# Optimization experiments

Hardware: AMD Instinct MI355X
Metric: run time of the kernel (lower is better)

The kernel has to match this reference:

```python
"""Two layers of a hybrid causal decoder trunk (gated-DeltaNet branch || chunked gMLP branch,
sigmoid-gated merge, sandwich RMSNorm, SwiGLU FFN), run for a prompt group and a sample group
that share the same weights.

Inputs:
  x_prompt    (BATCH, SEQ, D_MODEL)           new sequences, positions 0..SEQ-1
  x_sample    (DEC_BATCH, DEC_SEQ, D_MODEL)   new tokens at positions PAST_LEN..PAST_LEN+DEC_SEQ-1
  state_delta (DEPTH, DEC_BATCH, N_HEADS_A, HEAD_DK, HEAD_DV)  gated-delta recurrent matrices
  state_conv  (DEPTH, DEC_BATCH, CONV_W-1, D_CONV)              last pre-conv q/k/v rows
  + per-layer weights stacked on a leading DEPTH axis.
Outputs (tuple):
  y_prompt            (BATCH, SEQ, D_MODEL)
  y_sample            (DEC_BATCH, DEC_SEQ, D_MODEL)
  state_delta_prompt  (DEPTH, BATCH, N_HEADS_A, HEAD_DK, HEAD_DV)
  state_conv_prompt   (DEPTH, BATCH, CONV_W-1, D_CONV)
  chunk_v_prompt      (DEPTH, BATCH, SEQ - MLP_CHUNK*((SEQ-1)//MLP_CHUNK), D_B)   normalised v rows of last chunk
  state_delta_sample  (DEPTH, DEC_BATCH, N_HEADS_A, HEAD_DK, HEAD_DV)
  state_conv_sample   (DEPTH, DEC_BATCH, CONV_W-1, D_CONV)
  chunk_v_sample      (DEPTH, DEC_BATCH, DEC_SEQ, D_B)   normalised v rows of the new chunk
"""
import jax, jax.numpy as jnp
from jax import lax

D_MODEL = 1024
BATCH = 8
SEQ = 2048
DEPTH = 2
DEC_BATCH = 128
DEC_SEQ = 8

N_HEADS_A = 8
HEAD_DK = 128
HEAD_DV = 128
D_QK = N_HEADS_A * HEAD_DK
D_VA = N_HEADS_A * HEAD_DV
D_CONV = 2 * D_QK + D_VA
CONV_W = 4
DELTA_CHUNK = 64
MLP_CHUNK = 128
N_GROUPS_B = 8
D_B = 1024
GROUP_DIM_B = D_B // N_GROUPS_B
D_FF = ((8 * D_MODEL // 3 + 255) // 256) * 256
SPLIT_POINTS = (D_CONV,
                D_CONV + D_VA,
                D_CONV + D_VA + N_HEADS_A,
                D_CONV + D_VA + 2 * N_HEADS_A,
                D_CONV + D_VA + 2 * N_HEADS_A + 2 * D_B)
D_IN = D_CONV + D_VA + 2 * N_HEADS_A + 2 * D_B + 2 * D_MODEL


def rms_norm(x, w, eps=1e-6):
    xf = x.astype(jnp.float32)
    y = xf * lax.rsqrt(jnp.mean(jnp.square(xf), axis=-1, keepdims=True) + eps)
    return (y * w.astype(jnp.float32)).astype(x.dtype)


def layer_norm(x, w, b, eps=1e-5):
    xf = x.astype(jnp.float32)
    xc = xf - jnp.mean(xf, axis=-1, keepdims=True)
    var = jnp.mean(jnp.square(xc), axis=-1, keepdims=True)
    return (xc * lax.rsqrt(var + eps) * w.astype(jnp.float32) + b.astype(jnp.float32)).astype(x.dtype)


def l2_normalize(x, eps=1e-6):
    xf = x.astype(jnp.float32)
    return xf * lax.rsqrt(jnp.sum(jnp.square(xf), axis=-1, keepdims=True) + eps)


def causal_short_conv(x, buf, w):
    """Depthwise causal conv of width CONV_W with SiLU. x (N,T,C), buf (N,CONV_W-1,C), w (CONV_W,C)."""
    t = x.shape[1]
    xp = jnp.concatenate([buf.astype(x.dtype), x], axis=1)
    y = sum(w[i] * xp[:, i:i + t] for i in range(CONV_W))
    return jax.nn.silu(y), xp[:, -(CONV_W - 1):]


def gated_delta_chunked(q, k, v, g, beta, s0):
    """Chunked (WY) form of the per-token gated delta rule
    S_t = exp(g_t) (I - beta_t k_t k_t^T) S_{t-1} + beta_t k_t v_t^T,  o_t = S_t^T q_t.
    q,k (N,T,H,DK) unit-norm, v (N,T,H,DV), g,beta (N,T,H), s0 (N,H,DK,DV); all float32.
    Padding rows have k=v=0, beta=0, g=0 and leave the state unchanged."""
    n, t, h, dk = q.shape
    dv = v.shape[-1]
    c = min(DELTA_CHUNK, t)
    pad = (-t) % c
    n_c = (t + pad) // c

    def prep(arr):
        arr = jnp.pad(arr, [(0, 0), (0, pad)] + [(0, 0)] * (arr.ndim - 2))
        arr = arr.reshape((n, n_c, c, h) + arr.shape[3:])
        return jnp.swapaxes(jnp.swapaxes(arr, 0, 1), 2, 3)

    q = prep(q * HEAD_DK ** -0.5)
    k = prep(k)
    v = prep(v)
    g = prep(g)
    beta = prep(beta)
    gc = jnp.cumsum(g, axis=-1)
    idx = jnp.arange(c)
    causal = idx[:, None] >= idx[None, :]
    strict = idx[:, None] > idx[None, :]
    decay = jnp.exp(jnp.where(causal, gc[..., :, None] - gc[..., None, :], -jnp.inf))
    k_beta = k * beta[..., None]
    a_mat = jnp.where(strict, jnp.einsum('mnhik,mnhjk->mnhij', k_beta, k) * decay, 0.0)
    rhs = jnp.concatenate([v * beta[..., None], k_beta * jnp.exp(gc)[..., None]], axis=-1)
    sol = lax.linalg.triangular_solve(a_mat + jnp.eye(c, dtype=jnp.float32), rhs,
                                      left_side=True, lower=True, unit_diagonal=True)
    u, w = sol[..., :dv], sol[..., dv:]
    qk = jnp.einsum('mnhik,mnhjk->mnhij', q, k) * decay

    def step(s, inp):
        q_c, k_c, u_c, w_c, g_c, qk_c = inp
        v_new = u_c - jnp.einsum('nhck,nhkv->nhcv', w_c, s)
        o_c = (jnp.einsum('nhck,nhkv->nhcv', q_c * jnp.exp(g_c)[..., None], s)
               + jnp.einsum('nhij,nhjv->nhiv', qk_c, v_new))
        g_last = g_c[..., -1:]
        s = (s * jnp.exp(g_last)[..., None]
             + jnp.einsum('nhck,nhcv->nhkv', k_c * jnp.exp(g_last - g_c)[..., None], v_new))
        return s, o_c

    s_final, o = lax.scan(step, s0, (q, k, u, w, gc, qk))
    o = jnp.swapaxes(jnp.swapaxes(o, 2, 3), 0, 1).reshape(n, n_c * c, h, dv)[:, :t]
    return o, s_final


def delta_branch(qkv, z, a, b, conv_buf, s0, conv_w, a_log, dt_bias, norm_w):
    n, t, _ = qkv.shape
    qkv_c, new_buf = causal_short_conv(qkv, conv_buf, conv_w)
    q, k, v = jnp.split(qkv_c, [D_QK, 2 * D_QK], axis=-1)
    q = l2_normalize(q.reshape(n, t, N_HEADS_A, HEAD_DK))
    k = l2_normalize(k.reshape(n, t, N_HEADS_A, HEAD_DK))
    v = v.reshape(n, t, N_HEADS_A, HEAD_DV).astype(jnp.float32)
    g = -jnp.exp(a_log.astype(jnp.float32)) * jax.nn.softplus(a.astype(jnp.float32) + dt_bias.astype(jnp.float32))
    beta = jax.nn.sigmoid(b.astype(jnp.float32))
    o, s_new = gated_delta_chunked(q, k, v, g, beta, s0.astype(jnp.float32))
    o = rms_norm(o, norm_w) * jax.nn.silu(z.reshape(n, t, N_HEADS_A, HEAD_DV).astype(jnp.float32))
    return o.reshape(n, t, D_VA).astype(qkv.dtype), new_buf, s_new.astype(s0.dtype)


def chunk_mlp_branch(uv, ln_w, ln_b, w_spatial, b_spatial):
    """gMLP spatial gating inside 128-aligned chunks: u * (tril(W_s[g]) v + b[g]) per channel group."""
    n, t, _ = uv.shape
    u, v = jnp.split(jax.nn.gelu(uv, approximate=False), 2, axis=-1)
    v = layer_norm(v, ln_w, ln_b)
    c = min(MLP_CHUNK, t)
    pad = (-t) % c
    n_c = (t + pad) // c
    vc = jnp.pad(v, [(0, 0), (0, pad), (0, 0)]).reshape(n, n_c, c, N_GROUPS_B, GROUP_DIM_B)
    idx = jnp.arange(c)
    ws = jnp.where(idx[:, None] >= idx[None, :], w_spatial[:, :c, :c], 0.0)
    mixed = (jnp.einsum('gij,nmjgd->nmigd', ws, vc)
             + jnp.swapaxes(b_spatial[:, :c], 0, 1)[:, :, None])
    mixed = mixed.reshape(n, n_c * c, D_B)[:, :t]
    last_start = ((t - 1) // MLP_CHUNK) * MLP_CHUNK
    return u * mixed, v[:, last_start:]


def trunk_layer(x, conv_buf, s0, norm_pre_mix, w_in, conv_w, a_log, dt_bias, delta_norm_w,
                sgu_ln_w, sgu_ln_b, w_spatial, b_spatial, w_proj_a, w_proj_b, w_out,
                norm_post_mix, norm_pre_ffn, w_ffn_in, w_ffn_out, norm_post_ffn):
    h = rms_norm(x, norm_pre_mix)
    proj = jnp.einsum('btd,de->bte', h, w_in)
    qkv, z, a, b, uv, gates = jnp.split(proj, SPLIT_POINTS, axis=-1)
    o_a, new_buf, s_new = delta_branch(qkv, z, a, b, conv_buf, s0, conv_w, a_log, dt_bias, delta_norm_w)
    o_b, v_rows = chunk_mlp_branch(uv, sgu_ln_w, sgu_ln_b, w_spatial, b_spatial)
    g_a, g_b = jnp.split(gates, 2, axis=-1)
    merged = (jax.nn.sigmoid(g_a) * jnp.einsum('bte,ed->btd', o_a, w_proj_a)
              + jax.nn.sigmoid(g_b) * jnp.einsum('bte,ed->btd', o_b, w_proj_b))
    x = x + rms_norm(jnp.einsum('btd,de->bte', merged, w_out), norm_post_mix)
    h = rms_norm(x, norm_pre_ffn)
    gate, up = jnp.split(jnp.einsum('btd,df->btf', h, w_ffn_in), 2, axis=-1)
    x = x + rms_norm(jnp.einsum('btf,fd->btd', jax.nn.silu(gate) * up, w_ffn_out), norm_post_ffn)
    return x, s_new, new_buf, v_rows


def setup_inputs(seed: int = 0) -> dict:
    key = jax.random.key(seed)
    ks = jax.random.split(key, 24)
    f32 = jnp.float32

    def nrm(k, shape, scale):
        return jax.random.normal(k, shape, f32) * scale

    def gain(k, shape):
        return 1.0 + 0.05 * jax.random.normal(k, shape, f32)

    dt = jax.random.uniform(ks[8], (DEPTH, N_HEADS_A), f32, 0.001, 0.1)
    return {
        "x_prompt": nrm(ks[0], (BATCH, SEQ, D_MODEL), 1.0),
        "x_sample": nrm(ks[1], (DEC_BATCH, DEC_SEQ, D_MODEL), 1.0),
        "state_delta": nrm(ks[2], (DEPTH, DEC_BATCH, N_HEADS_A, HEAD_DK, HEAD_DV), 0.1),
        "state_conv": nrm(ks[3], (DEPTH, DEC_BATCH, CONV_W - 1, D_CONV), 1.0),
        "norm_pre_mix": gain(ks[4], (DEPTH, D_MODEL)),
        "w_in": nrm(ks[5], (DEPTH, D_MODEL, D_IN), D_MODEL ** -0.5),
        "conv_w": nrm(ks[6], (DEPTH, CONV_W, D_CONV), CONV_W ** -0.5),
        "a_log": jnp.log(jax.random.uniform(ks[7], (DEPTH, N_HEADS_A), f32, 1.0, 16.0)),
        "dt_bias": jnp.log(jnp.expm1(dt)),
        "delta_norm_w": gain(ks[9], (DEPTH, HEAD_DV)),
        "sgu_ln_w": gain(ks[10], (DEPTH, D_B)),
        "sgu_ln_b": nrm(ks[11], (DEPTH, D_B), 0.02),
        "w_spatial": nrm(ks[12], (DEPTH, N_GROUPS_B, MLP_CHUNK, MLP_CHUNK), MLP_CHUNK ** -0.5),
        "b_spatial": 1.0 + 0.1 * jax.random.normal(ks[13], (DEPTH, N_GROUPS_B, MLP_CHUNK), f32),
        "w_proj_a": nrm(ks[14], (DEPTH, D_VA, D_MODEL), D_VA ** -0.5),
        "w_proj_b": nrm(ks[15], (DEPTH, D_B, D_MODEL), D_B ** -0.5),
        "w_out": nrm(ks[16], (DEPTH, D_MODEL, D_MODEL), D_MODEL ** -0.5),
        "norm_post_mix": gain(ks[17], (DEPTH, D_MODEL)),
        "norm_pre_ffn": gain(ks[18], (DEPTH, D_MODEL)),
        "w_ffn_in": nrm(ks[19], (DEPTH, D_MODEL, 2 * D_FF), D_MODEL ** -0.5),
        "w_ffn_out": nrm(ks[20], (DEPTH, D_FF, D_MODEL), D_FF ** -0.5),
        "norm_post_ffn": gain(ks[21], (DEPTH, D_MODEL)),
    }


def reference(x_prompt, x_sample, state_delta, state_conv, norm_pre_mix, w_in, conv_w, a_log,
              dt_bias, delta_norm_w, sgu_ln_w, sgu_ln_b, w_spatial, b_spatial, w_proj_a, w_proj_b,
              w_out, norm_post_mix, norm_pre_ffn, w_ffn_in, w_ffn_out, norm_post_ffn):
    y_p, y_s = x_prompt, x_sample
    conv0 = jnp.zeros((BATCH, CONV_W - 1, D_CONV), x_prompt.dtype)
    s_zero = jnp.zeros((BATCH, N_HEADS_A, HEAD_DK, HEAD_DV), state_delta.dtype)
    sd_p, sc_p, cv_p, sd_s, sc_s, cv_s = [], [], [], [], [], []
    for l in range(DEPTH):
        p = dict(norm_pre_mix=norm_pre_mix[l], w_in=w_in[l], conv_w=conv_w[l], a_log=a_log[l],
                 dt_bias=dt_bias[l], delta_norm_w=delta_norm_w[l], sgu_ln_w=sgu_ln_w[l],
                 sgu_ln_b=sgu_ln_b[l], w_spatial=w_spatial[l], b_spatial=b_spatial[l],
                 w_proj_a=w_proj_a[l], w_proj_b=w_proj_b[l], w_out=w_out[l],
                 norm_post_mix=norm_post_mix[l], norm_pre_ffn=norm_pre_ffn[l],
                 w_ffn_in=w_ffn_in[l], w_ffn_out=w_ffn_out[l], norm_post_ffn=norm_post_ffn[l])
        y_p, s_new, buf_new, v_rows = trunk_layer(y_p, conv0, s_zero, **p)
        sd_p.append(s_new)
        sc_p.append(buf_new)
        cv_p.append(v_rows)
        y_s, s_new, buf_new, v_rows = trunk_layer(y_s, state_conv[l], state_delta[l], **p)
        sd_s.append(s_new)
        sc_s.append(buf_new)
        cv_s.append(v_rows)
    return (y_p, y_s, jnp.stack(sd_p), jnp.stack(sc_p), jnp.stack(cv_p),
            jnp.stack(sd_s), jnp.stack(sc_s), jnp.stack(cv_s))
```

## Files before the change

### kernel.hip

```cpp
#include <hip/hip_runtime.h>
#include <hip/hip_cooperative_groups.h>
#include <cstdio>
#include <cstdint>
namespace cg = cooperative_groups;

#ifndef MK_ONE_LAUNCH
#define MK_ONE_LAUNCH 1
#endif

constexpr int NWAVES = 8;
constexpr int DM = 1024, NB = 8, SEQ = 2048, DEPTH = 2, NS = 128, TS_ = 8, NH = 8, HD = 128, DCONV = 3072, DB = 1024, DFF = 2816, DIN = 8208;
constexpr int TP = NB * SEQ, TSM = NS * TS_, TT = TP + TSM;
constexpr size_t O_YP = 0, O_YS = (size_t)TP * DM, O_SDP = O_YS + (size_t)TSM * DM, O_SCP = O_SDP + (size_t)DEPTH * NB * NH * HD * HD,
                 O_CVP = O_SCP + (size_t)DEPTH * NB * 3 * DCONV, O_SDS = O_CVP + (size_t)DEPTH * NB * 128 * DB, O_SCS = O_SDS + (size_t)DEPTH * NS * NH * HD * HD,
                 O_CVS = O_SCS + (size_t)DEPTH * NS * 3 * DCONV, O_END = O_CVS + (size_t)DEPTH * NS * TS_ * DB;
constexpr size_t MiB = 1u << 20;
constexpr int LD_OAB = 2112, LD_PAB = 2112;
constexpr size_t WS_CTL = 0, WS_AB = 1 * MiB, WS_RSTD = 3 * MiB, WS_EG = 3 * MiB + 512 * 1024, WS_W = 4 * MiB, W_LAYER = 41 * MiB;
constexpr size_t W_IN = 0, W_PAB = 17 * MiB, W_OUT = 21 * MiB + 256 * 1024, W_FIN = 23 * MiB + 512 * 1024, W_FOUT = 35 * MiB + 256 * 1024, W_SP = 40 * MiB + 768 * 1024;
constexpr size_t WS_A = 86 * MiB, WS_C = 188 * MiB, WS_D = 222 * MiB, WS_E = 290 * MiB, WS_REC = 358 * MiB, WS_QKVS = 502 * MiB, WS_END = 508 * MiB;
constexpr size_t WS_QKVRAW = WS_A, WS_ORAW = WS_A, WS_H = WS_A, WS_Z = WS_C, WS_MERGED = WS_C, WS_UV = WS_D, WS_Y = WS_D, WS_GT = WS_E,
                 WS_XB = WS_REC, WS_OAB = WS_A;
constexpr int REC_BYTES = 73728, R_WN = 0, R_QG = 16384, R_KGT = 32768, R_QK = 49152, R_U = 57344, REC_FRAG_BYTES = 57344;
constexpr int LDS_BYTES = 163840;

namespace pg8 {
#define PG8_LAS __attribute__((address_space(3)))
typedef unsigned short bf16_t;
typedef short bf16x8 __attribute__((ext_vector_type(8)));
typedef float f32x4 __attribute__((ext_vector_type(4)));
typedef unsigned u32x4 __attribute__((ext_vector_type(4)));
constexpr int BM = 256, BK = 64, HALF = 128, HTB = HALF * BK * 2, STAGE_BYTES = 8 * HTB, NXCD = 8, WGM = 8;

__host__ __device__ __forceinline__ int lds_byte(int r, int c) { const int st = (r >> 4) * 2 + (c >> 5), rr = r & 15, cc = c & 31, ob = rr * 64 + cc * 2; return st * 1024 + (ob ^ (((ob >> 9) & 1) << 5)); }
__host__ __device__ __forceinline__ void stage_rc(int b, int& R, int& C) { const int st = b / 1024, sb = b % 1024, swz = sb ^ (((sb >> 9) & 1) << 5); R = (st >> 1) * 16 + swz / 64; C = (st & 1) * 32 + (swz % 64) / 2; }
__host__ __device__ __forceinline__ int perm32(int rho) { const int n = rho >> 4, i = rho & 15; return 8 * (i >> 2) + 4 * n + (i & 3); }

struct Unit { int pm, pn, qm; };
struct Gemm { const bf16_t* A; const bf16_t* Bt; int M, N, K, lda, ldb; };

struct StaticOrder {
    int nM, nN, nwg, G, c, pmaj;
    __host__ __device__ void init(int M, int N, int G_, int c_) { nM = M / BM; nN = N / BM; nwg = nM * nN; G = G_; c = c_; pmaj = 0; }
    __host__ __device__ bool next(int i, Unit& u) const {
        if (pmaj) {
            if (i > 0 || c >= 256) return false; const int x = c & 7, slot = c >> 3; u.pm = (slot >> 2) * 8 + x; u.pn = slot & 3; u.qm = 15; return true; }
        long L = (long)i * G + c; u.qm = 15;
        { const int full = nwg / G, rem = nwg - full * G;
          if (rem > 0 && i == full) {
              if (4 * rem <= G) { if (c >= 4 * rem) return false; L = (long)full * G + (c >> 2); u.qm = 1 << (c & 3); }
              else if (2 * rem <= G) { if (c >= 2 * rem) return false; L = (long)full * G + (c >> 1); u.qm = (c & 1) ? 12 : 3; } } }
        if (L >= nwg) return false;
        int wgid = (int)L; { const int q = nwg / NXCD, r = nwg % NXCD, xcd = wgid % NXCD, off = wgid / NXCD; wgid = (xcd < r ? xcd * (q + 1) : r * (q + 1) + (xcd - r) * q) + off; }
        const int nig = WGM * nN, gid = wgid / nig, fm = gid * WGM, gsz = (nM - fm) < WGM ? (nM - fm) : WGM;
        u.pm = fm + ((wgid % nig) % gsz); u.pn = (wgid % nig) / gsz; return true;
    }
    __device__ __forceinline__ void a_ready(const Unit&) const {}
    __device__ __forceinline__ void done(const Unit&) const {}
};

__device__ __forceinline__ unsigned cvt_pk_bf16(float lo, float hi) { unsigned r; asm volatile("v_cvt_pk_bf16_f32 %0, %1, %2" : "=v"(r) : "v"(lo), "v"(hi)); return r; }
typedef float f32x2 __attribute__((ext_vector_type(2)));
__device__ __forceinline__ f32x2 gelu_pk(f32x2 v) {
    const f32x2 av = __builtin_elementwise_abs(v), d = av * 0.2316418882f + 1.0f;
    f32x2 t; t.x = __builtin_amdgcn_rcpf(d.x); t.y = __builtin_amdgcn_rcpf(d.y);
    f32x2 q = t * 0.5307027145f + (-0.7265760135f); q = q * t + 0.7107068705f; q = q * t + (-0.142248368f); q = q * t + 0.127414796f; q = q * t;
    const f32x2 s = (v * v) * (-0.72134752044f);
    f32x2 e; e.x = __builtin_amdgcn_exp2f(s.x); e.y = __builtin_amdgcn_exp2f(s.y);
    const f32x2 m = v * (q * e), r = v - m;
    f32x2 o; o.x = v.x < 0.f ? m.x : r.x; o.y = v.y < 0.f ? m.y : r.y; return o;
}
__device__ __forceinline__ float sigm(float x) { return __builtin_amdgcn_rcpf(1.0f + __expf(-x)); }
__device__ __forceinline__ float bf2f(unsigned short u) { return __uint_as_float((unsigned)u << 16); }


struct EpiProj {
    static constexpr bool PERM = true, AFTER_DRAIN = false; static constexpr int MID_T = 0;
    unsigned char* ws;
    __device__ __forceinline__ void mid(f32x4 (&acc)[2][2][4][2], const Unit& u, int wr, int wc, int fr, int fq) const {}
    __device__ __forceinline__ void operator()(const f32x4 (&acc)[2][2][4][2], const Unit& u, int wr, int wc, int fr, int fq) const {
        const int row0 = u.pm * BM + wr * 64 + fr; const int pn = u.pn;
        bf16_t* base; int ld, colt; bool act = false;
        if (pn < 12) { base = (bf16_t*)(ws + WS_QKVRAW); ld = 3072; colt = pn * BM; }
        else if (pn < 16) { base = (bf16_t*)(ws + WS_Z); ld = 1024; colt = (pn - 12) * BM; }
        else if (pn < 24) { base = (bf16_t*)(ws + WS_UV); ld = 2048; colt = (pn - 16) * BM; act = true; }
        else { base = (bf16_t*)(ws + WS_GT); ld = 2048; colt = (pn - 24) * BM; }
        const int col0 = colt + wc * 32 + 8 * fq;
#pragma unroll
        for (int ai = 0; ai < 2; ++ai)
#pragma unroll
            for (int m = 0; m < 4; ++m) { if (!((u.qm >> (2 * ai)) & 3)) continue; const int row = row0 + ai * HALF + m * 16; bf16_t* rowp = base + (size_t)row * ld + col0;
#pragma unroll
                for (int bj = 0; bj < 2; ++bj) { if (!((u.qm >> (2 * ai + bj)) & 1)) continue; f32x4 v0 = acc[ai][bj][m][0], v1 = acc[ai][bj][m][1];
                    if (act) { f32x2 a = gelu_pk((f32x2){v0[0], v0[1]}), b = gelu_pk((f32x2){v0[2], v0[3]}), c = gelu_pk((f32x2){v1[0], v1[1]}), d = gelu_pk((f32x2){v1[2], v1[3]});
                        v0 = (f32x4){a.x, a.y, b.x, b.y}; v1 = (f32x4){c.x, c.y, d.x, d.y}; }
                    u32x4 w; w.x = cvt_pk_bf16(v0[0], v0[1]); w.y = cvt_pk_bf16(v0[2], v0[3]); w.z = cvt_pk_bf16(v1[0], v1[1]); w.w = cvt_pk_bf16(v1[2], v1[3]);
                    *(u32x4*)(rowp + bj * HALF) = w; } }
    }
};
struct EpiMerge {
    static constexpr bool PERM = true, AFTER_DRAIN = false; static constexpr int MID_T = 16;
    unsigned char* ws;
    __device__ __forceinline__ void mid(f32x4 (&acc)[2][2][4][2], const Unit& u, int wr, int wc, int fr, int fq) const {
        int row0 = u.pm * BM + wr * 64 + fr, col0 = u.pn * BM + wc * 32 + 8 * fq;
        asm volatile("" : "+v"(row0), "+v"(col0));
        const bf16_t* GT = (const bf16_t*)(ws + WS_GT);
#pragma unroll
        for (int ai = 0; ai < 2; ++ai) {
            u32x4 ga[4][2], gb[4][2];
#pragma unroll
            for (int m = 0; m < 4; ++m) { const bf16_t* gp = GT + (size_t)(row0 + ai * HALF + m * 16) * 2048 + col0;
#pragma unroll
                for (int bj = 0; bj < 2; ++bj) { ga[m][bj] = *(const u32x4*)(gp + bj * HALF); gb[m][bj] = *(const u32x4*)(gp + 1024 + bj * HALF); } }
#pragma unroll
            for (int m = 0; m < 4; ++m)
#pragma unroll
                for (int bj = 0; bj < 2; ++bj)
#pragma unroll
                    for (int n = 0; n < 2; ++n)
#pragma unroll
                        for (int e = 0; e < 4; ++e) { const unsigned wa = ga[m][bj][n * 2 + (e >> 1)], wb = gb[m][bj][n * 2 + (e >> 1)];
                            const float a = (e & 1) ? __uint_as_float(wa & 0xffff0000u) : __uint_as_float(wa << 16), b = (e & 1) ? __uint_as_float(wb & 0xffff0000u) : __uint_as_float(wb << 16);
                            acc[ai][bj][m][n][e] *= (1.0f + __expf(-b)) * __builtin_amdgcn_rcpf(1.0f + __expf(-a)); }
            asm volatile("" ::: "memory");
        }
    }
    __device__ __forceinline__ void operator()(const f32x4 (&acc)[2][2][4][2], const Unit& u, int wr, int wc, int fr, int fq) const {
        const int row0 = u.pm * BM + wr * 64 + fr, col0 = u.pn * BM + wc * 32 + 8 * fq; const bf16_t* GT = (const bf16_t*)(ws + WS_GT); bf16_t* O = (bf16_t*)(ws + WS_MERGED);
#pragma unroll
        for (int ai = 0; ai < 2; ++ai) {
            u32x4 gb[4][2];
#pragma unroll
            for (int m = 0; m < 4; ++m)
#pragma unroll
                for (int bj = 0; bj < 2; ++bj) gb[m][bj] = *(const u32x4*)(GT + (size_t)(row0 + ai * HALF + m * 16) * 2048 + 1024 + col0 + bj * HALF);
#pragma unroll
            for (int m = 0; m < 4; ++m) { const int row = row0 + ai * HALF + m * 16; bf16_t* rowp = O + (size_t)row * 1024 + col0;
#pragma unroll
                for (int bj = 0; bj < 2; ++bj) { float o[8];
#pragma unroll
                    for (int n = 0; n < 2; ++n)
#pragma unroll
                        for (int e = 0; e < 4; ++e) { const unsigned wb = gb[m][bj][n * 2 + (e >> 1)]; const float b = (e & 1) ? __uint_as_float(wb & 0xffff0000u) : __uint_as_float(wb << 16);
                            o[n * 4 + e] = acc[ai][bj][m][n][e] * sigm(b); }
                    u32x4 w; w.x = cvt_pk_bf16(o[0], o[1]); w.y = cvt_pk_bf16(o[2], o[3]); w.z = cvt_pk_bf16(o[4], o[5]); w.w = cvt_pk_bf16(o[6], o[7]);
                    *(u32x4*)(rowp + bj * HALF) = w; } }
        }
    }
};
struct EpiF32 {
    static constexpr bool PERM = true, AFTER_DRAIN = false; static constexpr int MID_T = 0;
    unsigned char* ws;
    __device__ __forceinline__ void mid(f32x4 (&acc)[2][2][4][2], const Unit& u, int wr, int wc, int fr, int fq) const {}
    __device__ __forceinline__ void operator()(const f32x4 (&acc)[2][2][4][2], const Unit& u, int wr, int wc, int fr, int fq) const {
        const int row0 = u.pm * BM + wr * 64 + fr, col0 = u.pn * BM + wc * 32 + 8 * fq; bf16_t* Y = (bf16_t*)(ws + WS_Y); constexpr int ldc = DM;
#pragma unroll
        for (int ai = 0; ai < 2; ++ai)
#pragma unroll
            for (int m = 0; m < 4; ++m) { if (!((u.qm >> (2 * ai)) & 3)) continue; bf16_t* rowp = Y + (size_t)(row0 + ai * HALF + m * 16) * ldc + col0;
#pragma unroll
                for (int bj = 0; bj < 2; ++bj) { if (!((u.qm >> (2 * ai + bj)) & 1)) continue; const f32x4 v0 = acc[ai][bj][m][0], v1 = acc[ai][bj][m][1];
                    u32x4 w; w.x = cvt_pk_bf16(v0[0], v0[1]); w.y = cvt_pk_bf16(v0[2], v0[3]); w.z = cvt_pk_bf16(v1[0], v1[1]); w.w = cvt_pk_bf16(v1[2], v1[3]);
                    *(u32x4*)(rowp + bj * HALF) = w; } }
    }
};
struct EpiSwiglu {
    static constexpr bool PERM = true, AFTER_DRAIN = false; static constexpr int MID_T = 0;
    unsigned char* ws;
    __device__ __forceinline__ void mid(f32x4 (&acc)[2][2][4][2], const Unit& u, int wr, int wc, int fr, int fq) const {}
    __device__ __forceinline__ void operator()(const f32x4 (&acc)[2][2][4][2], const Unit& u, int wr, int wc, int fr, int fq) const {
        const int row0 = u.pm * BM + wr * 64 + fr, col0 = u.pn * HALF + wc * 32 + 8 * fq; bf16_t* Hh = (bf16_t*)(ws + WS_H); constexpr int ldh = DFF;
#pragma unroll
        for (int ai = 0; ai < 2; ++ai)
#pragma unroll
            for (int m = 0; m < 4; ++m) { if (!((u.qm >> (2 * ai)) & 3)) continue; const int row = row0 + ai * HALF + m * 16; float o[8];
#pragma unroll
                for (int n = 0; n < 2; ++n)
#pragma unroll
                    for (int e = 0; e < 4; ++e) { const float g = acc[ai][0][m][n][e], up = acc[ai][1][m][n][e]; o[n * 4 + e] = g * sigm(g) * up; }
                u32x4 w; w.x = cvt_pk_bf16(o[0], o[1]); w.y = cvt_pk_bf16(o[2], o[3]); w.z = cvt_pk_bf16(o[4], o[5]); w.w = cvt_pk_bf16(o[6], o[7]);
                *(u32x4*)(Hh + (size_t)row * ldh + col0) = w; }
    }
};

struct EpiAny {
    static constexpr bool PERM = true, AFTER_DRAIN = false; static constexpr int MID_T = 1;
    int kind, mid_t;
    unsigned char* ws;
    __device__ __forceinline__ void mid(f32x4 (&acc)[2][2][4][2], const Unit& u, int wr, int wc, int fr, int fq) const { EpiMerge{ws}.mid(acc, u, wr, wc, fr, fq); }
    __device__ __forceinline__ void operator()(const f32x4 (&acc)[2][2][4][2], const Unit& u, int wr, int wc, int fr, int fq) const {
        if (kind == 0) EpiProj{ws}(acc, u, wr, wc, fr, fq); else if (kind == 1) EpiMerge{ws}(acc, u, wr, wc, fr, fq); else if (kind == 2) EpiF32{ws}(acc, u, wr, wc, fr, fq); else EpiSwiglu{ws}(acc, u, wr, wc, fr, fq);
    }
};

template <class Epi, class Sched, bool ALIGN_EPI = false, bool SP2 = false>
__device__ __forceinline__ void gemm_phase(PG8_LAS unsigned char* lds, const Gemm g, const Sched& S, const Epi& E) {
    int tid_ = threadIdx.x; asm volatile("" : "+v"(tid_));
    const int tid = tid_, wid = __builtin_amdgcn_readfirstlane(tid >> 6), lane = tid & 63, wr = wid >> 2, wc = wid & 3, fr = lane & 15, fq = lane >> 4;
    const int K = g.K, nt = K / BK;
    unsigned voffA[2], voffB[2];
#pragma unroll
    for (int i = 0; i < 2; ++i) { int R, C; stage_rc(tid * 16 + i * 8192, R, C); const int Rb = Epi::PERM ? ((R & ~31) + perm32(R & 31)) : R;
        voffA[i] = (unsigned)(R * g.lda + C) * 2u; voffB[i] = (unsigned)(Rb * g.ldb + C) * 2u; }
    const size_t kstep = (size_t)(BK * 2);
    const size_t hstepA = (size_t)HALF * g.lda * 2, hstepB = (size_t)HALF * g.ldb * 2;
    const size_t tstepA = 2 * hstepA, tstepB = 2 * hstepB;
    const unsigned ldsw = (unsigned)wid * 1024u;
    const int aoff = lds_byte(wr * 64 + fr, fq * 8), boff = lds_byte(wc * 32 + fr, fq * 8);
#define PG8_SA(b, h) (((b) * 2 + (h)) * HTB)
#define PG8_SB(b, h) ((4 + (b) * 2 + (h)) * HTB)
#define PG8_STAGE(bufoff, gbase, voff) do { _Pragma("unroll") for (int _i = 0; _i < 2; ++_i) \
        __builtin_amdgcn_global_load_lds((const unsigned*)((const char*)(gbase) + (voff)[_i]), (PG8_LAS unsigned*)(lds + (bufoff) + ldsw + _i * 8192), 16, 0, 0); } while (0)
#define PG8_LDA(dst, b, h) do { _Pragma("unroll") for (int m = 0; m < 4; ++m) _Pragma("unroll") for (int k = 0; k < 2; ++k) dst[m][k] = *(const PG8_LAS bf16x8*)(lds + PG8_SA(b, h) + aoff + m * 2048 + k * 1024); } while (0)
#define PG8_LDB(dst, b, h) do { _Pragma("unroll") for (int n = 0; n < 2; ++n) _Pragma("unroll") for (int k = 0; k < 2; ++k) dst[n][k] = *(const PG8_LAS bf16x8*)(lds + PG8_SB(b, h) + boff + n * 2048 + k * 1024); } while (0)
#define PG8_MMA(ai, bj, At, Bt) do { __builtin_amdgcn_s_setprio(1); _Pragma("unroll") for (int m = 0; m < 4; ++m) _Pragma("unroll") for (int n = 0; n < 2; ++n) _Pragma("unroll") for (int k = 0; k < 2; ++k) \
        acc[ai][bj][m][n] = __builtin_amdgcn_mfma_f32_16x16x32_bf16(Bt[n][k], At[m][k], acc[ai][bj][m][n], 0, 0, 0); __builtin_amdgcn_s_setprio(0); } while (0)
#define PG8_WAIT_V(n) asm volatile("s_waitcnt vmcnt(" #n ")" ::: "memory")
#define PG8_WAIT_L(n) asm volatile("s_waitcnt lgkmcnt(" #n ")" ::: "memory")
#define PG8_BAR __builtin_amdgcn_s_barrier()
#define PG8_SCHED __builtin_amdgcn_sched_barrier(0)
    Unit cur, nxt; int ui = 0;
    if (!S.next(0, cur)) return;
    f32x4 acc[2][2][4][2];
#pragma unroll
    for (int a = 0; a < 2; ++a)
#pragma unroll
        for (int b = 0; b < 2; ++b)
#pragma unroll
            for (int m = 0; m < 4; ++m)
#pragma unroll
                for (int n = 0; n < 2; ++n) acc[a][b][m][n] = (f32x4){0.f, 0.f, 0.f, 0.f};
    bf16x8 At[4][2], B0[2][2], B1[2][2];
    const char* cA = (const char*)g.A + (size_t)cur.pm * tstepA; const char* cB = (const char*)g.Bt + (size_t)cur.pn * tstepB;
    S.a_ready(cur);
    if constexpr (SP2) {
        PG8_STAGE(PG8_SB(0, 0), cB, voffB); PG8_STAGE(PG8_SB(0, 1), cB + hstepB, voffB); PG8_STAGE(PG8_SA(0, 0), cA, voffA); PG8_STAGE(PG8_SA(0, 1), cA + hstepA, voffA);
        if (wr == 1) PG8_BAR;
        PG8_WAIT_V(2); PG8_BAR;
        PG8_STAGE(PG8_SB(1, 0), cB + kstep, voffB); PG8_STAGE(PG8_SA(1, 0), cA + kstep, voffA); PG8_STAGE(PG8_SB(1, 1), cB + hstepB + kstep, voffB);
        PG8_WAIT_V(6); PG8_BAR;
    } else {
        PG8_STAGE(PG8_SB(0, 0), cB, voffB); PG8_STAGE(PG8_SA(0, 0), cA, voffA); PG8_STAGE(PG8_SB(0, 1), cB + hstepB, voffB); PG8_STAGE(PG8_SA(0, 1), cA + hstepA, voffA);
        if (wr == 1) PG8_BAR;
        PG8_WAIT_V(4); PG8_BAR;
        PG8_STAGE(PG8_SB(1, 0), cB + kstep, voffB); PG8_STAGE(PG8_SA(1, 0), cA + kstep, voffA); PG8_STAGE(PG8_SB(1, 1), cB + hstepB + kstep, voffB);
        PG8_WAIT_V(6); PG8_BAR;
    }
    for (;;) {
        const bool has_next = S.next(ui + 1, nxt);
        const char* nA = has_next ? (const char*)g.A + (size_t)nxt.pm * tstepA : cA; const char* nB = has_next ? (const char*)g.Bt + (size_t)nxt.pn * tstepB : cB;
        for (int t = 0; t < nt; t += 2) {
            const bool last = (t == nt - 2);
            const char* a1 = cA + (size_t)(t + 1) * kstep;
            const char* a2 = last ? nA : cA + (size_t)(t + 2) * kstep; const char* b2 = last ? nB : cB + (size_t)(t + 2) * kstep;
            const char* a3 = a2 + kstep; const char* b3 = b2 + kstep;
            if (last && has_next) S.a_ready(nxt);
            if constexpr (Epi::MID_T > 0) { if (t == E.mid_t) E.mid(acc, cur, wr, wc, fr, fq); }
            if constexpr (SP2) {
            PG8_LDB(B0, 0, 0); PG8_LDB(B1, 0, 1); PG8_SCHED; PG8_LDA(At, 0, 0); PG8_STAGE(PG8_SA(1, 1), a1 + hstepA, voffA);
            PG8_WAIT_V(8); PG8_WAIT_L(0); PG8_BAR; if (cur.qm & 1) PG8_MMA(0, 0, At, B0); if (cur.qm & 2) PG8_MMA(0, 1, At, B1); PG8_BAR; PG8_SCHED;
            PG8_LDA(At, 0, 1); PG8_STAGE(PG8_SB(0, 0), b2, voffB); PG8_STAGE(PG8_SB(0, 1), b2 + hstepB, voffB); PG8_STAGE(PG8_SA(0, 0), a2, voffA);
            PG8_WAIT_V(8); PG8_WAIT_L(0); PG8_BAR; if (cur.qm & 4) PG8_MMA(1, 0, At, B0); if (cur.qm & 8) PG8_MMA(1, 1, At, B1); PG8_BAR; PG8_SCHED;
            PG8_LDB(B0, 1, 0); PG8_LDB(B1, 1, 1); PG8_SCHED; PG8_LDA(At, 1, 0); PG8_STAGE(PG8_SA(0, 1), a2 + hstepA, voffA);
            PG8_WAIT_V(8); PG8_WAIT_L(0); PG8_BAR; if (cur.qm & 1) PG8_MMA(0, 0, At, B0); if (cur.qm & 2) PG8_MMA(0, 1, At, B1); PG8_BAR; PG8_SCHED;
            PG8_LDA(At, 1, 1); PG8_STAGE(PG8_SB(1, 0), b3, voffB); PG8_STAGE(PG8_SB(1, 1), b3 + hstepB, voffB); PG8_STAGE(PG8_SA(1, 0), a3, voffA);
            PG8_WAIT_V(8); PG8_WAIT_L(0); PG8_BAR; if (cur.qm & 4) PG8_MMA(1, 0, At, B0); if (cur.qm & 8) PG8_MMA(1, 1, At, B1); PG8_BAR; PG8_SCHED;
            } else {
            PG8_LDB(B0, 0, 0); PG8_SCHED; PG8_LDA(At, 0, 0); PG8_STAGE(PG8_SA(1, 1), a1 + hstepA, voffA);
            PG8_WAIT_L(8); PG8_BAR; PG8_WAIT_L(0); PG8_MMA(0, 0, At, B0); PG8_BAR; PG8_SCHED;
            PG8_LDB(B1, 0, 1); PG8_STAGE(PG8_SB(0, 0), b2, voffB);
            PG8_BAR; PG8_WAIT_L(0); PG8_MMA(0, 1, At, B1); PG8_BAR;
            PG8_LDA(At, 0, 1); PG8_STAGE(PG8_SA(0, 0), a2, voffA);
            PG8_BAR; PG8_WAIT_L(0); PG8_MMA(1, 0, At, B0); PG8_BAR; PG8_SCHED;
            PG8_STAGE(PG8_SB(0, 1), b2 + hstepB, voffB);
            PG8_WAIT_V(6); PG8_BAR; PG8_MMA(1, 1, At, B1); PG8_BAR;
            PG8_LDB(B0, 1, 0); PG8_SCHED; PG8_LDA(At, 1, 0); PG8_STAGE(PG8_SA(0, 1), a2 + hstepA, voffA);
            PG8_WAIT_L(8); PG8_BAR; PG8_WAIT_L(0); PG8_MMA(0, 0, At, B0); PG8_BAR; PG8_SCHED;
            PG8_LDB(B1, 1, 1); PG8_STAGE(PG8_SB(1, 0), b3, voffB);
            PG8_BAR; PG8_WAIT_L(0); PG8_MMA(0, 1, At, B1); PG8_BAR;
            PG8_LDA(At, 1, 1); PG8_STAGE(PG8_SA(1, 0), a3, voffA);
            PG8_BAR; PG8_WAIT_L(0); PG8_MMA(1, 0, At, B0); PG8_BAR; PG8_SCHED;
            PG8_STAGE(PG8_SB(1, 1), b3 + hstepB, voffB);
            PG8_WAIT_V(6); PG8_BAR; PG8_MMA(1, 1, At, B1); PG8_BAR;
            }
        }
        if constexpr (ALIGN_EPI) { if (wr == 0) PG8_BAR; }
        if constexpr (!Epi::AFTER_DRAIN) { E(acc, cur, wr, wc, fr, fq); S.done(cur); }
        if (!has_next) break;
#pragma unroll
        for (int a = 0; a < 2; ++a)
#pragma unroll
            for (int b = 0; b < 2; ++b)
#pragma unroll
                for (int m = 0; m < 4; ++m)
#pragma unroll
                    for (int n = 0; n < 2; ++n) acc[a][b][m][n] = (f32x4){0.f, 0.f, 0.f, 0.f};
        cur = nxt; cA = nA; cB = nB; ++ui;
        if constexpr (ALIGN_EPI) { if (wr == 1) PG8_BAR; }
    }
    PG8_WAIT_V(0);
    if constexpr (!ALIGN_EPI) { if (wr == 0) PG8_BAR; }
    PG8_BAR;
#undef PG8_SA
#undef PG8_SB
#undef PG8_STAGE
#undef PG8_LDA
#undef PG8_LDB
#undef PG8_MMA
#undef PG8_WAIT_V
#undef PG8_WAIT_L
#undef PG8_BAR
#undef PG8_SCHED
}
}


#define LAS __attribute__((address_space(3)))
#define DI __device__ __forceinline__
typedef unsigned short bf16;
typedef unsigned v4u __attribute__((ext_vector_type(4)));
typedef unsigned v2u __attribute__((ext_vector_type(2)));
typedef float f32x4 __attribute__((ext_vector_type(4)));
#define LDS_WAIT() asm volatile("s_waitcnt lgkmcnt(0)" ::: "memory")

typedef __bf16 bfv2_ __attribute__((ext_vector_type(2)));
typedef float f32v2_ __attribute__((ext_vector_type(2)));
DI unsigned pk2(float lo, float hi) { return __builtin_bit_cast(unsigned, __builtin_convertvector((f32v2_){lo, hi}, bfv2_)); }
DI unsigned f2bf(float f) { unsigned u = __builtin_bit_cast(unsigned, f); return (u + 0x7fffu + ((u >> 16) & 1u)) >> 16; }
DI unsigned pk2s(float lo, float hi) { return f2bf(lo) | (f2bf(hi) << 16); }
DI float bflo(unsigned w) { return __uint_as_float(w << 16); }
DI float bfhi(unsigned w) { return __uint_as_float(w & 0xffff0000u); }
template <int K> DI float shx(float v) {
    if constexpr (K < 32) return __builtin_bit_cast(float, __builtin_amdgcn_ds_swizzle(__builtin_bit_cast(int, v), (K << 10) | 0x1f));
    else return __shfl_xor(v, 32);
}
DI float wave_sum(float v) {
    v += shx<1>(v); v += shx<2>(v); v += shx<4>(v); v += shx<8>(v); v += shx<16>(v); v += shx<32>(v);
    return v;
}
template <int N, int K> DI void wave_sum_step(float (&v)[N]) { float t[N];
#pragma unroll
    for (int i = 0; i < N; ++i) t[i] = shx<K>(v[i]);
#pragma unroll
    for (int i = 0; i < N; ++i) v[i] += t[i]; }
template <int N> DI void wave_sum_n(float (&v)[N]) {
    wave_sum_step<N, 1>(v); wave_sum_step<N, 2>(v); wave_sum_step<N, 4>(v); wave_sum_step<N, 8>(v); wave_sum_step<N, 16>(v); wave_sum_step<N, 32>(v);
}
DI float sigmoidf_(float x) { return __builtin_amdgcn_rcpf(1.0f + __expf(-x)); }
DI float siluf_(float x) { return x * __builtin_amdgcn_rcpf(1.0f + __expf(-x)); }
DI float rsq_(float x) { return __builtin_amdgcn_rsqf(x); }
DI float softplus_(float x) { const float y = __expf(x); return (y < 0.03f) ? y * (1.0f - y * (0.5f - y * (0.33333333f - 0.25f * y))) : __logf(1.0f + y); }

struct Args { const float* in[22]; float* out; unsigned char* ws; int ph_lo, ph_hi; };
struct KIn {
    DI const float* operator[](int k) const { auto kp = __builtin_amdgcn_kernarg_segment_ptr(); asm volatile("" : "+s"(kp));
        return ((const float* const __attribute__((address_space(4)))*)kp)[k]; }
};
struct Frame { LAS unsigned char* lds; int tid, lane, wave, G, bid; KIn in; float* out; unsigned char* ws; };

struct TrDesc { const float* W; const float* scale; bf16* WT; int ldsrc, k0, c0, ldk, n0, koff; };
DI void tr_load(const TrDesc& d, float (&wv_)[32], float (&sc_)[32], int lane) {
#pragma unroll
    for (int i = 0; i < 32; ++i) { const int kk = 2 * i + (lane >> 5); wv_[i] = d.W[(size_t)(d.k0 + kk) * d.ldsrc + d.c0 + (lane & 31)]; sc_[i] = d.scale ? d.scale[d.k0 + kk] : 1.0f; }
}
DI void tr_store(const TrDesc& d, const float (&wv_)[32], const float (&sc_)[32], LAS float* scr, int lane) {
#pragma unroll
    for (int i = 0; i < 32; ++i) { const int kk = 2 * i + (lane >> 5); scr[kk * 33 + (lane & 31)] = wv_[i] * sc_[i]; }
    LDS_WAIT(); asm volatile("" ::: "memory");
    const int c = lane & 7;
#pragma unroll
    for (int j = 0; j < 4; ++j) { const int n = (lane >> 3) + 8 * j; const LAS float* s = scr + (8 * c) * 33 + n;
        v4u o; o.x = pk2(s[0 * 33], s[1 * 33]); o.y = pk2(s[2 * 33], s[3 * 33]); o.z = pk2(s[4 * 33], s[5 * 33]); o.w = pk2(s[6 * 33], s[7 * 33]);
        *(v4u*)(d.WT + (size_t)(d.n0 + n) * d.ldk + d.koff + d.k0 + 8 * c) = o; }
    LDS_WAIT(); asm volatile("" ::: "memory");
}
constexpr int I_IN = 16 * 256, I_P = 16 * 32, I_FI = 16 * 176, I_FO = 44 * 32, I_L = I_IN + 3 * I_P + I_FI + I_FO, WT_CM = 3072;
DI TrDesc tr_decode(Frame& F, int it) {
    const int l = it / I_L; int r = it % I_L; unsigned char* wl = F.ws + WS_W + (size_t)l * W_LAYER; TrDesc d;
    if (r < I_IN) { const int kb = r / 256, nb = r % 256, n0 = 32 * nb, c0 = n0 + (n0 >= 4096 ? 16 : 0);
        d = TrDesc{F.in[5] + (size_t)l * DM * DIN, F.in[4] + l * DM, (bf16*)(wl + W_IN), DIN, 64 * kb, c0, DM, n0, 0}; return d; } r -= I_IN;
    if (r < I_P) { const int kb = r / 32, nb = r % 32; d = TrDesc{F.in[14] + (size_t)l * DM * DM, nullptr, (bf16*)(wl + W_PAB), DM, 64 * kb, 32 * nb, LD_PAB, 32 * nb, 0}; return d; } r -= I_P;
    if (r < I_P) { const int kb = r / 32, nb = r % 32; d = TrDesc{F.in[15] + (size_t)l * DM * DM, nullptr, (bf16*)(wl + W_PAB), DM, 64 * kb, 32 * nb, LD_PAB, 32 * nb, 1024}; return d; } r -= I_P;
    if (r < I_P) { const int kb = r / 32, nb = r % 32; d = TrDesc{F.in[16] + (size_t)l * DM * DM, nullptr, (bf16*)(wl + W_OUT), DM, 64 * kb, 32 * nb, DM, 32 * nb, 0}; return d; } r -= I_P;
    if (r < I_FI) { const int kb = r / 176, nb = r % 176, n0 = 32 * nb, p = n0 / 256, j = n0 % 256, c0 = (j < 128) ? 128 * p + j : DFF + 128 * p + (j - 128);
        d = TrDesc{F.in[19] + (size_t)l * DM * 2 * DFF, F.in[18] + l * DM, (bf16*)(wl + W_FIN), 2 * DFF, 64 * kb, c0, DM, n0, 0}; return d; } r -= I_FI;
    { const int kb = r / 32, nb = r % 32; d = TrDesc{F.in[20] + (size_t)l * DFF * DM, nullptr, (bf16*)(wl + W_FOUT), DM, 64 * kb, 32 * nb, DFF, 32 * nb, 0}; return d; }
}
DI void tr_range(Frame& F, int first, int last, int idx, int cnt) {
    LAS float* scr = (LAS float*)(F.lds + F.wave * 16384);
    const int it0 = first + idx;
    if (it0 < last) {
        float wa[32], sa[32], wb[32], sb[32];
        TrDesc d0 = tr_decode(F, it0); tr_load(d0, wa, sa, F.lane);
#pragma unroll 1
        for (int it = it0; it < last; it += cnt) {
            const bool hn = it + cnt < last;
            TrDesc d1 = d0; if (hn) { d1 = tr_decode(F, it + cnt); tr_load(d1, wb, sb, F.lane); }
            tr_store(d0, wa, sa, scr, F.lane);
            d0 = d1;
#pragma unroll
            for (int i = 0; i < 32; ++i) { wa[i] = wb[i]; sa[i] = sb[i]; }
        }
    }
}
DI void p0_weights(Frame& F) {
    tr_range(F, 0, I_L, F.bid * NWAVES + F.wave, F.G * NWAVES);
    for (int i = F.bid * 512 + F.tid; i < DEPTH * NH * 128 * 128; i += F.G * 512) { const int l = i >> 17, rem = i & 131071, ii = (rem >> 7) & 127, jj = rem & 127;
        ((bf16*)(F.ws + WS_W + (size_t)l * W_LAYER + W_SP))[rem] = (bf16)((jj <= ii) ? f2bf(F.in[12][i]) : 0u); }
}

constexpr int WAB_LDB = 2064, WAB_LO = 16 * WAB_LDB;
DI void load_wab_lds(Frame& F, int lab) {
    __syncthreads();
    { const float* wp = F.in[5] + (size_t)lab * DM * DIN + 4096; const float* nw = F.in[4] + lab * DM; float a_[32], b_[32];
#pragma unroll
      for (int j = 0; j < 32; ++j) { const int i = F.tid + j * (NWAVES * 64), c = i & 15, k = i >> 4; a_[j] = wp[(size_t)k * DIN + c]; b_[j] = nw[k]; }
#pragma unroll
      for (int j = 0; j < 32; ++j) { const int i = F.tid + j * (NWAVES * 64), c = i & 15, k = i >> 4; const float w = a_[j] * b_[j]; const unsigned hi = f2bf(w); const float lo = w - bflo(hi);
          *(LAS unsigned short*)(F.lds + c * WAB_LDB + 2 * k) = (unsigned short)hi; *(LAS unsigned short*)(F.lds + WAB_LO + c * WAB_LDB + 2 * k) = (unsigned short)f2bf(lo); } }
    __syncthreads();
}
DI void ab_tile(Frame& F, int lab, int t) {
    const int lane = F.lane, r = lane & 15, kg = lane >> 4;
    asm volatile("s_waitcnt vmcnt(0)" ::: "memory");
    const bf16* xp = (const bf16*)(F.ws + WS_XB) + (size_t)(16 * t + r) * DM + 8 * kg;
    const LAS unsigned char* bp = F.lds + r * WAB_LDB + 16 * kg;
    f32x4 acc = (f32x4){0.f, 0.f, 0.f, 0.f};
#pragma unroll 1
    for (int k0 = 0; k0 < 32; k0 += 8) {
        v4u xa[8];
#pragma unroll
        for (int kk = 0; kk < 8; ++kk) xa[kk] = *(const v4u*)(xp + 32 * (k0 + kk));
#pragma unroll
        for (int kk = 0; kk < 8; ++kk) { const pg8::bf16x8 av = __builtin_bit_cast(pg8::bf16x8, xa[kk]);
            const pg8::bf16x8 bh = *(const LAS pg8::bf16x8*)(bp + 64 * (k0 + kk)), bl = *(const LAS pg8::bf16x8*)(bp + WAB_LO + 64 * (k0 + kk));
            acc = __builtin_amdgcn_mfma_f32_16x16x32_bf16(av, bh, acc, 0, 0, 0); acc = __builtin_amdgcn_mfma_f32_16x16x32_bf16(av, bl, acc, 0, 0, 0); }
    }
    const float dtb = F.in[8][lab * NH + (r & 7)], alg = F.in[7][lab * NH + (r & 7)];
#pragma unroll
    for (int reg = 0; reg < 4; ++reg) { const float a = acc[reg]; float rr_;
        if (r < 8) { const float xx = a + dtb; const float sp = (xx > 20.f) ? xx : softplus_(xx); rr_ = -__expf(alg) * sp; } else rr_ = sigmoidf_(a);
        ((float*)(F.ws + WS_AB))[(size_t)(16 * t + 4 * kg + reg) * 16 + r] = rr_; }
}
constexpr int RB = 4;
DI void rowprep(Frame& F, const f32x4 (&v)[RB][4], const int (&row)[RB], const bool (&ok)[RB], int lab) {
    float s[RB];
#pragma unroll
    for (int k = 0; k < RB; ++k) { s[k] = 0.f;
#pragma unroll
        for (int j = 0; j < 4; ++j) s[k] += (v[k][j].x * v[k][j].x + v[k][j].y * v[k][j].y) + (v[k][j].z * v[k][j].z + v[k][j].w * v[k][j].w); }
    wave_sum_n<RB>(s);
    float rstd[RB];
#pragma unroll
    for (int k = 0; k < RB; ++k) { rstd[k] = rsq_(s[k] * (1.0f / DM) + 1e-6f);
        if (ok[k]) {
            v2u* xb = (v2u*)((bf16*)(F.ws + WS_XB) + (size_t)row[k] * DM) + F.lane;
#pragma unroll
            for (int j = 0; j < 4; ++j) { const f32x4 t = v[k][j] * rstd[k]; v2u o; o.x = pk2(t.x, t.y); o.y = pk2(t.z, t.w); xb[64 * j] = o; } } }
    (void)lab;
}
DI void p0_batch(Frame& F, const int (&row)[RB], const bool (&ok)[RB]) {
    f32x4 v[RB][4];
#pragma unroll
    for (int k = 0; k < RB; ++k) { const float* xr = (row[k] < TP) ? F.in[0] + (size_t)row[k] * DM : F.in[1] + (size_t)(row[k] - TP) * DM;
#pragma unroll
        for (int j = 0; j < 4; ++j) v[k][j] = ((const f32x4*)xr)[F.lane + 64 * j]; }
    rowprep(F, v, row, ok, 0);
}
DI void p0_rows(Frame& F) {
    load_wab_lds(F, 0);
    const int slot = F.wave * F.G + F.bid, NGW = F.G * NWAVES;
    for (int t = slot; t < TT / 16; t += NGW) {
#pragma unroll 1
        for (int it = 0; it < 4; ++it) { int row[RB]; bool ok[RB];
#pragma unroll
            for (int k = 0; k < RB; ++k) { row[k] = 16 * t + 4 * it + k; ok[k] = true; }
            p0_batch(F, row, ok); }
        ab_tile(F, 0, t);
    }
}
DI void rows_batch(Frame& F, const bf16* Y, const f32x4 (&ww)[4], bool x_from_in, bool fin, int lab, const int (&row)[RB], const bool (&ok)[RB]) {
    f32x4 x[RB][4]; float s[RB];
    {
        f32x4 y[RB][4];
#pragma unroll
        for (int k = 0; k < RB; ++k) {
            const float* xr = x_from_in ? ((row[k] < TP) ? F.in[0] + (size_t)row[k] * DM : F.in[1] + (size_t)(row[k] - TP) * DM) : F.out + (size_t)row[k] * DM;
            s[k] = 0.f;
#pragma unroll
            for (int j = 0; j < 4; ++j) { const v2u yw = ((const v2u*)(Y + (size_t)row[k] * DM))[F.lane + 64 * j]; y[k][j] = (f32x4){bflo(yw.x), bfhi(yw.x), bflo(yw.y), bfhi(yw.y)}; x[k][j] = ((const f32x4*)xr)[F.lane + 64 * j];
                s[k] += (y[k][j].x * y[k][j].x + y[k][j].y * y[k][j].y) + (y[k][j].z * y[k][j].z + y[k][j].w * y[k][j].w); } }
        wave_sum_n<RB>(s);
#pragma unroll
        for (int k = 0; k < RB; ++k) { const float ry = rsq_(s[k] * (1.0f / DM) + 1e-6f);
#pragma unroll
            for (int j = 0; j < 4; ++j) { x[k][j] = x[k][j] + y[k][j] * ry * ww[j]; if (ok[k]) ((f32x4*)(F.out + (size_t)row[k] * DM))[F.lane + 64 * j] = x[k][j]; } }
    }
    if (!fin) rowprep(F, x, row, ok, lab);
}
DI void rows_residual(Frame& F, const bf16* Y, const float* w, bool x_from_in, bool fin, int lab) {
    const bool tilemaj = !fin && lab >= 0;
    if (tilemaj) load_wab_lds(F, lab);
    const int gw = F.bid * NWAVES + F.wave, NGW = F.G * NWAVES;
    f32x4 ww[4];
#pragma unroll
    for (int j = 0; j < 4; ++j) ww[j] = ((const f32x4*)w)[F.lane + 64 * j];
    if (tilemaj) {
        const int slot = F.wave * F.G + F.bid;
        for (int t = slot; t < TT / 16; t += NGW) {
#pragma unroll 1
            for (int it = 0; it < 4; ++it) { int row[RB]; bool ok[RB];
#pragma unroll
                for (int k = 0; k < RB; ++k) { row[k] = 16 * t + 4 * it + k; ok[k] = true; }
                rows_batch(F, Y, ww, x_from_in, fin, lab, row, ok); }
            ab_tile(F, lab, t);
        }
    } else {
        for (int base = gw; base < TT; base += NGW * RB) { int row[RB]; bool ok[RB];
#pragma unroll
            for (int k = 0; k < RB; ++k) { const int r = base + k * NGW; ok[k] = r < TT; row[k] = ok[k] ? r : base; }
            rows_batch(F, Y, ww, x_from_in, fin, lab, row, ok); }
    }
}

typedef short s16x4 __attribute__((ext_vector_type(4)));
typedef short bf16x8 __attribute__((ext_vector_type(8)));
typedef float f32x8 __attribute__((ext_vector_type(8)));
typedef float f32x16 __attribute__((ext_vector_type(16)));
typedef float f32x2_ __attribute__((ext_vector_type(2)));
typedef __bf16 bfv8 __attribute__((ext_vector_type(8)));
#define MFMA32(a, b, c) __builtin_amdgcn_mfma_f32_32x32x16_bf16((a), (b), (c), 0, 0, 0)
DI int crow(int reg, int h) { return (reg & 3) + 8 * (reg >> 2) + 4 * h; }
DI bf16x8 pack_lo(const f32x16& x) { const f32x8 v = __builtin_shufflevector(x, x, 0, 1, 2, 3, 4, 5, 6, 7); return __builtin_bit_cast(bf16x8, __builtin_convertvector(v, bfv8)); }
DI bf16x8 pack_hi(const f32x16& x) { const f32x8 v = __builtin_shufflevector(x, x, 8, 9, 10, 11, 12, 13, 14, 15); return __builtin_bit_cast(bf16x8, __builtin_convertvector(v, bfv8)); }
DI f32x16 zero16() { f32x16 z;
#pragma unroll
    for (int i = 0; i < 16; ++i) z[i] = 0.f; return z; }

DI void e1_conv_sample(Frame& F, int l) {
    const int gw = F.bid * NWAVES + F.wave, NGW = F.G * NWAVES, lane = F.lane;
    const bf16* raw = (const bf16*)(F.ws + WS_QKVRAW); bf16* qc = (bf16*)(F.ws + WS_QKVS);
    const float* cw = F.in[6] + (size_t)l * 4 * DCONV; const float* scin = F.in[3];
    for (int it = gw; it < TSM * 3; it += NGW) {
        const int srow = it / 3, part = it - 3 * srow, row = TP + srow, seq = srow / TS_, t = srow % TS_;
        const float* sc = scin + ((size_t)l * NS + seq) * 3 * DCONV;
        float* sco = F.out + O_SCS + ((size_t)l * NS + seq) * 3 * DCONV;
#pragma unroll 1
        for (int s0 = 0; s0 < 8; s0 += 4) {
            unsigned xw[4][4]; f32x2_ sv[4][4], wv[4][4];
#pragma unroll
            for (int i = 0; i < 4; ++i) { const int tt = t - 3 + i, si = (t + i) < 3 ? (t + i) : 2;
#pragma unroll
                for (int sg = 0; sg < 4; ++sg) { const int ch = part * 1024 + (s0 + sg) * 128 + 2 * lane;
                    xw[i][sg] = *(const unsigned*)(raw + (size_t)(tt >= 0 ? row - 3 + i : row) * DCONV + ch);
                    sv[i][sg] = *(const f32x2_*)(sc + (size_t)si * DCONV + ch); wv[i][sg] = *(const f32x2_*)(cw + i * DCONV + ch); } }
            float a0[4], a1[4], ss[4];
#pragma unroll
            for (int sg = 0; sg < 4; ++sg) { a0[sg] = 0.f; a1[sg] = 0.f;
#pragma unroll
                for (int i = 0; i < 4; ++i) { const int tt = t - 3 + i; const float x0 = tt >= 0 ? bflo(xw[i][sg]) : sv[i][sg].x, x1 = tt >= 0 ? bfhi(xw[i][sg]) : sv[i][sg].y; a0[sg] += wv[i][sg].x * x0; a1[sg] += wv[i][sg].y * x1; }
                if (t >= TS_ - 3) { const int ch = part * 1024 + (s0 + sg) * 128 + 2 * lane; *(f32x2_*)(sco + (size_t)(t - (TS_ - 3)) * DCONV + ch) = (f32x2_){bflo(xw[3][sg]), bfhi(xw[3][sg])}; }
                a0[sg] = siluf_(a0[sg]); a1[sg] = siluf_(a1[sg]); ss[sg] = a0[sg] * a0[sg] + a1[sg] * a1[sg]; }
            if (part < 2) wave_sum_n<4>(ss);
#pragma unroll
            for (int sg = 0; sg < 4; ++sg) { const float scl = (part < 2) ? rsq_(ss[sg] + 1e-6f) * (part == 0 ? 0.08838834764831845f : 1.0f) : 1.0f;
                *(unsigned*)(qc + (size_t)srow * DCONV + part * 1024 + (s0 + sg) * 128 + 2 * lane) = pk2(a0[sg] * scl, a1[sg] * scl); }
        }
    }
}

constexpr int PL_KN = 0, PL_QS = 17408, PL_RT = 34816, PL_AF = 71680, PL_AB = 89088, PL_T = 91648, PL_T0T = 100864, PL_G = 103424, PL_RT2 = 103936, PL_RTB = PL_RT2 - PL_RT;
constexpr int KN_LD = 136, RT_LD = 72, AF_LD = 68, AB_LD = 40, T_LD = 72, T0T_LD = 40;
DI bf16x8 lds_frag(const LAS unsigned char* p) { return *(const LAS bf16x8*)p; }
DI bf16x8 lds_frag_perm(const LAS unsigned char* p) {
    const s16x4 lo = *(const LAS s16x4*)p, hi = *(const LAS s16x4*)(p + 16); return __builtin_shufflevector(lo, hi, 0, 1, 2, 3, 4, 5, 6, 7); }
struct PrepIn { unsigned xr[3][11]; float gl, bl; };
DI void prep_load(Frame& F, int unit, PrepIn& pi) {
    const int c = unit & 31, h = (unit >> 5) & 7, b = unit >> 8, row0 = b * SEQ + 64 * c, i0 = 8 * F.wave, cp = F.lane;
    const bf16* raw = (const bf16*)(F.ws + WS_QKVRAW); const float* ab = (const float*)(F.ws + WS_AB);
    pi.gl = ab[(size_t)(row0 + F.lane) * 16 + h]; pi.bl = ab[(size_t)(row0 + F.lane) * 16 + 8 + h];
#pragma unroll
    for (int a = 0; a < 3; ++a) { const int col = a * 1024 + h * HD + 2 * cp;
#pragma unroll
        for (int ii = 0; ii < 11; ++ii) { const int tt = 64 * c + i0 - 3 + ii; pi.xr[a][ii] = *(const unsigned*)(raw + (size_t)(tt >= 0 ? row0 + i0 - 3 + ii : row0) * DCONV + col); } }
}
DI void prep_s1(Frame& F, int l, int unit, PrepIn& pi, int next_unit, int rtoff) {
    const int c = unit & 31, h = (unit >> 5) & 7, b = unit >> 8;
    const int row0 = b * SEQ + 64 * c, w = F.wave, lane = F.lane, r = lane & 31, hh = lane >> 5;
    LAS unsigned char* lds = F.lds;
    unsigned char* rec = F.ws + WS_REC + (size_t)unit * REC_BYTES;
    (void)c; (void)h; (void)b; (void)row0; (void)r; (void)hh; (void)rec; (void)w; (void)lds;
    const float* cw = F.in[6] + (size_t)l * 4 * DCONV;
    const float gl = pi.gl, bl = pi.bl;
    float gc = gl;
#pragma unroll
    for (int o = 1; o < 64; o <<= 1) { const float t = __shfl_up(gc, o); if (lane >= o) gc += t; }
    const float glast = __shfl(gc, 63);
    if (w == 0) { ((LAS float*)(lds + PL_G))[lane] = gc; ((LAS float*)(lds + PL_G))[64 + lane] = bl; if (lane == 0) ((float*)(F.ws + WS_EG))[unit] = __expf(glast); }
    {
        const int cp = lane, i0 = 8 * w;
#pragma unroll
        for (int a = 0; a < 3; ++a) {
            const int col = a * 1024 + h * HD + 2 * cp; float x[11][2];
#pragma unroll
            for (int ii = 0; ii < 11; ++ii) { const int tt = 64 * c + i0 - 3 + ii; x[ii][0] = tt >= 0 ? bflo(pi.xr[a][ii]) : 0.f; x[ii][1] = tt >= 0 ? bfhi(pi.xr[a][ii]) : 0.f; }
            float wv[4][2];
#pragma unroll
            for (int i = 0; i < 4; ++i) { const f32x2_ t2 = *(const f32x2_*)(cw + i * DCONV + col); wv[i][0] = t2.x; wv[i][1] = t2.y; }
            if (c == 31 && w == 7) {
                float* sco = F.out + O_SCP + ((size_t)l * NB + b) * 3 * DCONV + col;
#pragma unroll
                for (int j = 0; j < 3; ++j) { sco[(size_t)j * DCONV] = x[8 + j][0]; sco[(size_t)j * DCONV + 1] = x[8 + j][1]; }
            }
            float y[8][2];
#pragma unroll
            for (int rr = 0; rr < 8; ++rr)
#pragma unroll
                for (int e = 0; e < 2; ++e) { float acc = 0.f;
#pragma unroll
                    for (int i = 0; i < 4; ++i) acc += wv[i][e] * x[rr + i][e];
                    y[rr][e] = siluf_(acc); }
            if (a < 2) {
                float ssq[8];
#pragma unroll
                for (int rr = 0; rr < 8; ++rr) ssq[rr] = y[rr][0] * y[rr][0] + y[rr][1] * y[rr][1];
                wave_sum_n<8>(ssq);
#pragma unroll
                for (int rr = 0; rr < 8; ++rr) { const float sc = rsq_(ssq[rr] + 1e-6f) * (a == 0 ? 0.08838834764831845f : 1.0f); y[rr][0] *= sc; y[rr][1] *= sc; }
            }
            if (a == 0) {
#pragma unroll
                for (int rr = 0; rr < 8; ++rr) { const int i = i0 + rr; const float ei = __expf(__shfl(gc, i0 + rr));
                    *(LAS unsigned*)(lds + PL_QS + (i * KN_LD + 2 * cp) * 2) = pk2(y[rr][0], y[rr][1]);
                    const int dk = 2 * cp, fidx = (((i >> 5) * 4 + (dk >> 5)) * 2 + ((dk >> 4) & 1)), ln = (i & 31) + 32 * ((dk >> 2) & 1), el = ((dk >> 3) & 1) * 4 + (dk & 3);
                    *(unsigned*)(rec + R_QG + fidx * 1024 + ln * 16 + el * 2) = pk2(y[rr][0] * ei, y[rr][1] * ei); }
            } else {
                unsigned r0[4], r1[4];
#pragma unroll
                for (int rr = 0; rr < 8; ++rr) { const float bi_ = __shfl(bl, i0 + rr); const float f = (a == 1) ? bi_ * __expf(__shfl(gc, i0 + rr)) : bi_; const unsigned p0 = f2bf(y[rr][0] * f), p1 = f2bf(y[rr][1] * f);
                    if (rr & 1) { r0[rr >> 1] |= p0 << 16; r1[rr >> 1] |= p1 << 16; } else { r0[rr >> 1] = p0; r1[rr >> 1] = p1; } }
                const int n0 = (a == 1 ? 128 : 0) + 2 * cp;
                *(LAS v4u*)(lds + PL_RT + rtoff + (n0 * RT_LD + i0) * 2) = (v4u){r0[0], r0[1], r0[2], r0[3]};
                *(LAS v4u*)(lds + PL_RT + rtoff + ((n0 + 1) * RT_LD + i0) * 2) = (v4u){r1[0], r1[1], r1[2], r1[3]};
                if (a == 1) {
#pragma unroll
                    for (int rr = 0; rr < 8; ++rr) *(LAS unsigned*)(lds + PL_KN + ((i0 + rr) * KN_LD + 2 * cp) * 2) = pk2(y[rr][0], y[rr][1]);
                    float d[8];
#pragma unroll
                    for (int rr = 0; rr < 8; ++rr) d[rr] = __expf(glast - __shfl(gc, i0 + rr));
#pragma unroll
                    for (int e = 0; e < 2; ++e) { const int dk = 2 * cp + e; const int fidx = ((dk >> 5) * 2 + (i0 >> 5)) * 2 + ((i0 >> 4) & 1), el = ((i0 >> 3) & 1) * 4;
                        *(v2u*)(rec + R_KGT + fidx * 1024 + ((dk & 31)) * 16 + el * 2) = (v2u){pk2(y[0][e] * d[0], y[1][e] * d[1]), pk2(y[2][e] * d[2], y[3][e] * d[3])};
                        *(v2u*)(rec + R_KGT + fidx * 1024 + ((dk & 31) + 32) * 16 + el * 2) = (v2u){pk2(y[4][e] * d[4], y[5][e] * d[5]), pk2(y[6][e] * d[6], y[7][e] * d[7])}; }
                }
            }
        }
    }
    if (next_unit >= 0) prep_load(F, next_unit, pi);
}
DI void prep_s2(Frame& F, int unit) {
    const int c = unit & 31, h = (unit >> 5) & 7, b = unit >> 8;
    const int row0 = b * SEQ + 64 * c, w = F.wave, lane = F.lane, r = lane & 31, hh = lane >> 5;
    LAS unsigned char* lds = F.lds;
    unsigned char* rec = F.ws + WS_REC + (size_t)unit * REC_BYTES;
    (void)c; (void)h; (void)b; (void)row0; (void)r; (void)hh; (void)rec; (void)w; (void)lds;
    if (w < 6) {
        int ln_ = lane; asm volatile("" : "+v"(ln_)); const int r = ln_ & 31, hh = ln_ >> 5;
        const int ta = (w == 1 || w == 2 || w == 5) ? 1 : 0, tb = (w == 2 || w == 4 || w == 5) ? 1 : 0; const bool iskk = w < 3;
        f32x16 acc = zero16();
        const LAS unsigned char* ap = lds + PL_KN + ((32 * ta + r) * KN_LD + 8 * hh) * 2;
        const LAS unsigned char* bp = lds + (iskk ? PL_KN : PL_QS) + ((32 * tb + r) * KN_LD + 8 * hh) * 2;
#pragma unroll
        for (int ks = 0; ks < 8; ++ks) acc = MFMA32(lds_frag(ap + ks * 32), lds_frag(bp + ks * 32), acc);
        const LAS float* gcl = (const LAS float*)(lds + PL_G); const LAS float* bel = gcl + 64;
        const int cidx = 32 * tb + r; const float gcc = gcl[cidx];
        if (iskk) {
#pragma unroll
            for (int reg = 0; reg < 16; ++reg) { const int i = 32 * ta + crow(reg, hh); const float v = (i > cidx) ? bel[i] * acc[reg] * __expf(gcl[i] - gcc) : 0.f;
                *(LAS float*)(lds + PL_AF + (i * AF_LD + cidx) * 4) = v;
                if (w == 1) *(LAS unsigned short*)(lds + PL_AB + ((i - 32) * AB_LD + cidx) * 2) = (unsigned short)f2bf(v); }
        } else {
#pragma unroll
            for (int reg = 0; reg < 16; ++reg) { const int j = 32 * ta + crow(reg, hh); acc[reg] = (cidx >= j) ? acc[reg] * __expf(gcc - gcl[j]) : 0.f; }
            unsigned char* dst = rec + R_QK + (size_t)((tb * 2 + ta) * 2) * 1024 + ln_ * 16;
            *(bf16x8*)dst = pack_lo(acc); *(bf16x8*)(dst + 1024) = pack_hi(acc);
        }
    } else if (w == 6) {
        const bf16x8 z = {0, 0, 0, 0, 0, 0, 0, 0}; unsigned char* dst = rec + R_QK + (size_t)((0 * 2 + 1) * 2) * 1024 + lane * 16; *(bf16x8*)dst = z; *(bf16x8*)(dst + 1024) = z;
    }
}
DI void prep_s34(Frame& F) {
    const int w = 0, lane = F.lane, r = lane & 31, hh = lane >> 5; LAS unsigned char* lds = F.lds;
    if (w == 0) {
        const int bsel = hh, cc = r; float T[32];
        const LAS float* arow = (const LAS float*)(lds + PL_AF) + (32 * bsel) * AF_LD + 32 * bsel;
#pragma unroll
        for (int i = 0; i < 32; ++i) { float acc = (i == cc) ? 1.f : 0.f;
#pragma unroll
            for (int q = 0; q < (i + 3) / 4; ++q) { const f32x4 a4 = *(const LAS f32x4*)(arow + i * AF_LD + 4 * q);
#pragma unroll
                for (int e = 0; e < 4; ++e) if (4 * q + e < i) acc -= a4[e] * T[4 * q + e]; }
            T[i] = acc; if ((i & 1) == 1) asm volatile("" ::: "memory"); }
#pragma unroll
        for (int i = 0; i < 32; ++i) { *(LAS unsigned short*)(lds + PL_T + ((32 * bsel + i) * T_LD + 32 * bsel + cc) * 2) = (unsigned short)f2bf(T[i]);
            if (bsel == 0) *(LAS unsigned short*)(lds + PL_T + (i * T_LD + 32 + cc) * 2) = 0; }
        if (bsel == 0) {
#pragma unroll
            for (int q = 0; q < 4; ++q) *(LAS v4u*)(lds + PL_T0T + (cc * T0T_LD + 8 * q) * 2) = (v4u){pk2s(T[8 * q], T[8 * q + 1]), pk2s(T[8 * q + 2], T[8 * q + 3]), pk2s(T[8 * q + 4], T[8 * q + 5]), pk2s(T[8 * q + 6], T[8 * q + 7])}; }
    }
    if (w == 0) {
        int ln_ = lane; asm volatile("" : "+v"(ln_)); const int r = ln_ & 31, hh = ln_ >> 5;
        f32x16 P = zero16();
#pragma unroll
        for (int s2 = 0; s2 < 2; ++s2) P = MFMA32(lds_frag(lds + PL_AB + (r * AB_LD + 16 * s2 + 8 * hh) * 2), lds_frag(lds + PL_T0T + (r * T0T_LD + 16 * s2 + 8 * hh) * 2), P);
        f32x16 X = zero16();
        X = MFMA32(lds_frag_perm(lds + PL_T + ((32 + r) * T_LD + 32 + 4 * hh) * 2), pack_lo(P), X);
        X = MFMA32(lds_frag_perm(lds + PL_T + ((32 + r) * T_LD + 32 + 16 + 4 * hh) * 2), pack_hi(P), X);
#pragma unroll
        for (int reg = 0; reg < 16; ++reg) *(LAS unsigned short*)(lds + PL_T + ((32 + crow(reg, hh)) * T_LD + r) * 2) = (unsigned short)f2bf(-X[reg]);
    }
}
DI void prep_s5(Frame& F, int unit, int rtoff) {
    const int c = unit & 31, h = (unit >> 5) & 7, b = unit >> 8;
    const int row0 = b * SEQ + 64 * c, w = F.wave, lane = F.lane, r = lane & 31, hh = lane >> 5;
    LAS unsigned char* lds = F.lds;
    unsigned char* rec = F.ws + WS_REC + (size_t)unit * REC_BYTES;
    (void)c; (void)h; (void)b; (void)row0; (void)r; (void)hh; (void)rec; (void)w; (void)lds;
    int ln5_ = lane; asm volatile("" : "+v"(ln5_));
    if (w < 4) {
        const int r = ln5_ & 31, hh = ln5_ >> 5;
#pragma unroll
        for (int mt = 0; mt < 2; ++mt) { f32x16 acc = zero16();
#pragma unroll
            for (int ks = 0; ks < 4; ++ks) if (ks < 2 * (mt + 1)) acc = MFMA32(lds_frag(lds + PL_T + ((32 * mt + r) * T_LD + 16 * ks + 8 * hh) * 2), lds_frag(lds + PL_RT + rtoff + ((32 * w + r) * RT_LD + 16 * ks + 8 * hh) * 2), acc);
            unsigned char* dst = rec + R_U + (size_t)((w * 2 + mt) * 64 + lane) * 32;
            *(bf16x8*)dst = pack_lo(acc); *(bf16x8*)(dst + 16) = pack_hi(acc); }
    } else {
        const int kt = w - 4, r = ln5_ & 31, hh = ln5_ >> 5;
#pragma unroll
        for (int it = 0; it < 2; ++it) { f32x16 acc = zero16();
#pragma unroll
            for (int ks = 0; ks < 4; ++ks) if (ks < 2 * (it + 1)) acc = MFMA32(lds_frag(lds + PL_RT + rtoff + ((128 + 32 * kt + r) * RT_LD + 16 * ks + 8 * hh) * 2), lds_frag(lds + PL_T + ((32 * it + r) * T_LD + 16 * ks + 8 * hh) * 2), acc);
#pragma unroll
            for (int reg = 0; reg < 16; ++reg) acc[reg] = -acc[reg];
            unsigned char* dst = rec + R_WN + (size_t)(((it * 4 + kt) * 2) * 64 + lane) * 16;
            *(bf16x8*)dst = pack_lo(acc); *(bf16x8*)(dst + 1024) = pack_hi(acc); }
    }
}
DI void prep_phase(Frame& F, int l) {
    constexpr int NU = NB * NH * 32;
    if (F.bid < NU) {
        PrepIn pi; const int u0 = F.bid;
        prep_load(F, u0, pi);
        prep_s1(F, l, u0, pi, (u0 + F.G < NU) ? u0 + F.G : -1, 0); __syncthreads();
        prep_s2(F, u0); __syncthreads();
#pragma unroll 1
        for (int k = 0; ; ++k) { const int u = u0 + k * F.G, un = u + F.G; const bool has_next = un < NU;
            if (F.wave == 0) prep_s34(F);
            if (has_next) prep_s1(F, l, un, pi, (un + F.G < NU) ? un + F.G : -1, ((k + 1) & 1) * PL_RTB);
            __syncthreads();
            prep_s5(F, u, (k & 1) * PL_RTB);
            if (has_next) prep_s2(F, un);
            __syncthreads();
            if (!has_next) break;
        }
    }
    e1_conv_sample(F, l);
}

constexpr int SC_OB = 2 * REC_FRAG_BYTES, OB_LD = 136, OB_BYTES = 64 * OB_LD * 2, SC_DNW = SC_OB + 2 * OB_BYTES;
DI void scan_finish(Frame& F, int l, int b, int h, int c, const LAS unsigned char* ob, const v4u (&zr)[4], int t4) {
    const int row = t4 >> 2, seg = t4 & 3;
    const LAS float* dnw = (const LAS float*)(F.lds + SC_DNW) + seg * 32;
    v4u ov[4]; float ss = 0.f;
#pragma unroll
    for (int q = 0; q < 4; ++q) { ov[q] = *(const LAS v4u*)(ob + row * (OB_LD * 2) + seg * 64 + q * 16);
#pragma unroll
        for (int e = 0; e < 4; ++e) { const float a = bflo(ov[q][e]), bb = bfhi(ov[q][e]); ss += a * a + bb * bb; } }
    ss += __shfl_xor(ss, 1); ss += __shfl_xor(ss, 2);
    const float rs = rsq_(ss * (1.0f / HD) + 1e-6f);
    bf16* dst = (bf16*)(F.ws + WS_OAB) + (size_t)(b * SEQ + 64 * c + row) * LD_OAB + h * HD + seg * 32;
#pragma unroll
    for (int q = 0; q < 4; ++q) { v4u o4;
#pragma unroll
        for (int e = 0; e < 4; ++e) { const float a = bflo(ov[q][e]) * rs * dnw[q * 8 + 2 * e] * siluf_(bflo(zr[q][e])), bb = bfhi(ov[q][e]) * rs * dnw[q * 8 + 2 * e + 1] * siluf_(bfhi(zr[q][e])); o4[e] = pk2(a, bb); }
        *(v4u*)(dst + q * 8) = o4; }
}
DI void scan_unit(Frame& F, int l, int bh) {
    const int w = F.wave, lane = F.lane, r = lane & 31, hh = lane >> 5, b = bh >> 3, h = bh & 7;
    LAS unsigned char* lds = F.lds;
    const unsigned char* rec0 = F.ws + WS_REC + (size_t)bh * 32 * REC_BYTES;
    const float egl = ((const float*)(F.ws + WS_EG))[bh * 32 + (lane & 31)];
    const int t4 = F.tid - 256;
    const bf16* zbase = (const bf16*)(F.ws + WS_Z) + (size_t)(b * SEQ + (t4 >> 2)) * DM + h * HD + (t4 & 3) * 32;
    f32x16 S[4];
#pragma unroll
    for (int k = 0; k < 4; ++k) S[k] = zero16();
#define SCAN_DMA(cidx, buf) do { const unsigned char* src_ = rec0 + (size_t)(cidx) * REC_BYTES; _Pragma("unroll") for (int it_ = 0; it_ < 7; ++it_) \
        __builtin_amdgcn_global_load_lds((const unsigned*)(src_ + (it_ * 8 + w) * 1024 + lane * 16), (LAS unsigned*)(lds + (buf) * REC_FRAG_BYTES + (it_ * 8 + w) * 1024), 16, 0, 0); } while (0)
    SCAN_DMA(0, 0);
    v4u pf[4];
    if (F.tid < HD) ((LAS float*)(lds + SC_DNW))[F.tid] = F.in[9][l * HD + F.tid];
    if (w < 4) {
#pragma unroll
        for (int mt = 0; mt < 2; ++mt) { const unsigned char* up = rec0 + R_U + (size_t)((w * 2 + mt) * 64 + lane) * 32; pf[mt * 2] = *(const v4u*)up; pf[mt * 2 + 1] = *(const v4u*)(up + 16); }
    }
#pragma unroll 1
    for (int c = 0; c < 32; ++c) {
        asm volatile("s_waitcnt vmcnt(0)" ::: "memory");
        __syncthreads();
        if (w < 4) {
            f32x16 vn[2];
#pragma unroll
            for (int mt = 0; mt < 2; ++mt)
#pragma unroll
                for (int q = 0; q < 2; ++q)
#pragma unroll
                    for (int e = 0; e < 4; ++e) { vn[mt][q * 8 + 2 * e] = bflo(pf[mt * 2 + q][e]); vn[mt][q * 8 + 2 * e + 1] = bfhi(pf[mt * 2 + q][e]); }
            __builtin_amdgcn_sched_barrier(0);
            if (c + 1 < 32) {
                SCAN_DMA(c + 1, (c + 1) & 1);
#pragma unroll
                for (int mt = 0; mt < 2; ++mt) { const unsigned char* up = rec0 + (size_t)(c + 1) * REC_BYTES + R_U + (size_t)((w * 2 + mt) * 64 + lane) * 32; pf[mt * 2] = *(const v4u*)up; pf[mt * 2 + 1] = *(const v4u*)(up + 16); }
            }
            __builtin_amdgcn_sched_barrier(0);
            const LAS unsigned char* fb = lds + (c & 1) * REC_FRAG_BYTES + lane * 16;
            const float eg = __shfl(egl, c);
            f32x16 o[2]; o[0] = zero16(); o[1] = zero16();
            bf16x8 f0[4], f1[4], f2[4];
#define SB_ __builtin_amdgcn_sched_barrier(0)
#define LDW(kt, s2, f) do { f[0] = lds_frag(fb + R_WN + ((0 * 4 + (kt)) * 2 + (s2)) * 1024); f[1] = lds_frag(fb + R_WN + ((1 * 4 + (kt)) * 2 + (s2)) * 1024); \
                f[2] = lds_frag(fb + R_QG + ((0 * 4 + (kt)) * 2 + (s2)) * 1024); f[3] = lds_frag(fb + R_QG + ((1 * 4 + (kt)) * 2 + (s2)) * 1024); SB_; } while (0)
#define MMW(kt, s2, f) do { const bf16x8 sb_ = (s2) ? pack_hi(S[kt]) : pack_lo(S[kt]); \
                vn[0] = MFMA32(f[0], sb_, vn[0]); vn[1] = MFMA32(f[1], sb_, vn[1]); o[0] = MFMA32(f[2], sb_, o[0]); o[1] = MFMA32(f[3], sb_, o[1]); SB_; } while (0)
#define LDQK(s2, f) do { f[0] = lds_frag(fb + R_QK + ((0 * 2 + 0) * 2 + (s2)) * 1024); f[1] = lds_frag(fb + R_QK + ((1 * 2 + 0) * 2 + (s2)) * 1024); f[2] = lds_frag(fb + R_QK + ((1 * 2 + 1) * 2 + (s2)) * 1024); SB_; } while (0)
#define LDK(it, s2, f) do { _Pragma("unroll") for (int kt_ = 0; kt_ < 4; ++kt_) f[kt_] = lds_frag(fb + R_KGT + ((kt_ * 2 + (it)) * 2 + (s2)) * 1024); SB_; } while (0)
#define MMK(f, vb_) do { _Pragma("unroll") for (int kt_ = 0; kt_ < 4; ++kt_) S[kt_] = MFMA32(f[kt_], vb_, S[kt_]); SB_; } while (0)
            LDW(0, 0, f0); LDW(0, 1, f1);
            LDW(1, 0, f2); MMW(0, 0, f0);
            LDW(1, 1, f0); MMW(0, 1, f1);
            LDW(2, 0, f1); MMW(1, 0, f2);
            LDW(2, 1, f2); MMW(1, 1, f0);
            LDW(3, 0, f0); MMW(2, 0, f1);
            LDW(3, 1, f1); MMW(2, 1, f2);
            LDQK(0, f2);   MMW(3, 0, f0);
            LDQK(1, f0);   MMW(3, 1, f1);
#pragma unroll
            for (int kt = 0; kt < 4; ++kt)
#pragma unroll
                for (int reg = 0; reg < 16; ++reg) S[kt][reg] *= eg;
            const bf16x8 v00 = pack_lo(vn[0]), v01 = pack_hi(vn[0]), v10 = pack_lo(vn[1]), v11 = pack_hi(vn[1]);
            LDK(0, 0, f1);
            o[0] = MFMA32(f2[0], v00, o[0]); o[1] = MFMA32(f2[1], v00, o[1]); o[1] = MFMA32(f2[2], v10, o[1]); SB_;
            LDK(0, 1, f2);
            o[0] = MFMA32(f0[0], v01, o[0]); o[1] = MFMA32(f0[1], v01, o[1]); o[1] = MFMA32(f0[2], v11, o[1]); SB_;
            LDK(1, 0, f0); MMK(f1, v00);
            LDK(1, 1, f1); MMK(f2, v01);
            MMK(f0, v10); MMK(f1, v11);
#undef LDW
#undef MMW
#undef LDQK
#undef LDK
#undef MMK
#undef SB_
            LAS unsigned char* ob = lds + SC_OB + (c & 1) * OB_BYTES + (32 * w + r) * 2;
#pragma unroll
            for (int mt = 0; mt < 2; ++mt)
#pragma unroll
                for (int reg = 0; reg < 16; reg += 2) { const unsigned pw = pk2(o[mt][reg], o[mt][reg + 1]); *(LAS unsigned short*)(ob + (32 * mt + crow(reg, hh)) * (OB_LD * 2)) = (unsigned short)pw; *(LAS unsigned short*)(ob + (32 * mt + crow(reg + 1, hh)) * (OB_LD * 2)) = (unsigned short)(pw >> 16); }
        } else {
            if (c + 1 < 32) SCAN_DMA(c + 1, (c + 1) & 1);
            if (c > 0) scan_finish(F, l, b, h, c - 1, lds + SC_OB + ((c - 1) & 1) * OB_BYTES, pf, t4);
#pragma unroll
            for (int q = 0; q < 4; ++q) pf[q] = *(const v4u*)(zbase + (size_t)(64 * c) * DM + q * 8);
        }
    }
#undef SCAN_DMA
    asm volatile("s_waitcnt vmcnt(0)" ::: "memory");
    __syncthreads();
    if (w < 4) {
        float* so = F.out + O_SDP + (((size_t)l * NB + b) * NH + h) * HD * HD + 32 * w + r;
#pragma unroll
        for (int kt = 0; kt < 4; ++kt)
#pragma unroll
            for (int reg = 0; reg < 16; ++reg) so[(size_t)(32 * kt + crow(reg, hh)) * HD] = S[kt][reg];
    } else scan_finish(F, l, b, h, 31, lds + SC_OB + (31 & 1) * OB_BYTES, pf, t4);
    __syncthreads();
}

DI void d_units_sample4(Frame& F, int l, int ubase) {
    const int w = F.wave, lane = F.lane, unit = ubase + (w >> 1), half = w & 1, seq = unit >> 3, h = unit & 7;
    const bf16* qc = (const bf16*)(F.ws + WS_QKVS); const float* ab = (const float*)(F.ws + WS_AB);
    const int row0 = TP + seq * TS_, dv = half * 64 + lane;
    LAS unsigned char* wl = F.lds + w * 8192;
    LAS unsigned char* ol = F.lds + 65536 + (w >> 1) * 4096;
    { const int t = lane >> 3, part = (lane >> 2) & 1, ch = lane & 3; const v4u* src = (const v4u*)(qc + (size_t)(row0 - TP + t) * DCONV + part * 1024 + h * HD + ch * 32);
      LAS f32x4* dst = (LAS f32x4*)(wl + t * 1024 + part * 512 + ch * 128);
#pragma unroll
      for (int q = 0; q < 4; ++q) { const v4u a = src[q]; dst[2 * q] = (f32x4){bflo(a.x), bfhi(a.x), bflo(a.y), bfhi(a.y)}; dst[2 * q + 1] = (f32x4){bflo(a.z), bfhi(a.z), bflo(a.w), bfhi(a.w)}; } }
    float gt[8], bt[8], vv[8];
#pragma unroll
    for (int t = 0; t < 8; ++t) { gt[t] = ab[(size_t)(row0 + t) * 16 + h]; bt[t] = ab[(size_t)(row0 + t) * 16 + 8 + h]; vv[t] = pg8::bf2f(qc[(size_t)(row0 - TP + t) * DCONV + 2048 + h * HD + dv]); }
    {
        f32x2_ S[64];
        { const float* s0 = F.in[2] + (((size_t)l * NS + seq) * NH + h) * HD * HD + dv;
#pragma unroll
          for (int k = 0; k < 64; ++k) { S[k].x = s0[(size_t)(2 * k) * HD]; S[k].y = s0[(size_t)(2 * k + 1) * HD]; } }
#pragma unroll 1
        for (int t = 0; t < TS_; ++t) {
            float g = gt[0], beta = bt[0], vt = vv[0];
#pragma unroll
            for (int i = 1; i < 8; ++i) { if (t == i) { g = gt[i]; beta = bt[i]; vt = vv[i]; } }
            const float e = __expf(g);
            const LAS f32x4* kp = (const LAS f32x4*)(wl + t * 1024 + 512); const LAS f32x4* qp = (const LAS f32x4*)(wl + t * 1024);
            f32x2_ ks2 = (f32x2_){0.f, 0.f};
#pragma unroll
            for (int c = 0; c < 32; ++c) { const f32x4 kw = kp[c]; ks2 = ks2 + (f32x2_){kw.x, kw.y} * S[2 * c]; ks2 = ks2 + (f32x2_){kw.z, kw.w} * S[2 * c + 1];
                if ((c & 7) == 7) asm volatile("" ::: "memory"); }
            const float dlt = beta * (vt - e * (ks2.x + ks2.y));
            f32x2_ o2 = (f32x2_){0.f, 0.f};
#pragma unroll
            for (int c = 0; c < 32; ++c) { const f32x4 kw = kp[c], qw = qp[c];
                S[2 * c] = S[2 * c] * e + (f32x2_){kw.x, kw.y} * dlt; o2 = o2 + (f32x2_){qw.x, qw.y} * S[2 * c];
                S[2 * c + 1] = S[2 * c + 1] * e + (f32x2_){kw.z, kw.w} * dlt; o2 = o2 + (f32x2_){qw.z, qw.w} * S[2 * c + 1];
                if ((c & 3) == 3) asm volatile("" ::: "memory"); }
            *(LAS float*)(ol + (t * 128 + dv) * 4) = o2.x + o2.y;
        }
        float* so = F.out + O_SDS + (((size_t)l * NS + seq) * NH + h) * HD * HD + dv;
#pragma unroll
        for (int k = 0; k < 64; ++k) { so[(size_t)(2 * k) * HD] = S[k].x; so[(size_t)(2 * k + 1) * HD] = S[k].y; }
    }
    __syncthreads();
    const bf16* z = (const bf16*)(F.ws + WS_Z); bf16* oab = (bf16*)(F.ws + WS_OAB); const float* dnw = F.in[9] + l * HD;
    const float w0 = dnw[2 * lane], w1 = dnw[2 * lane + 1];
    f32x2_ ov[4]; float ss[4]; unsigned zw[4];
#pragma unroll
    for (int k = 0; k < 4; ++k) { const int t = 4 * half + k; ov[k] = *(const LAS f32x2_*)(ol + (t * 128 + 2 * lane) * 4); ss[k] = ov[k].x * ov[k].x + ov[k].y * ov[k].y; zw[k] = *(const unsigned*)(z + (size_t)(row0 + t) * DM + h * HD + 2 * lane); }
    wave_sum_n<4>(ss);
#pragma unroll
    for (int k = 0; k < 4; ++k) { const int t = 4 * half + k; const float rs = rsq_(ss[k] * (1.0f / HD) + 1e-6f);
        *(unsigned*)(oab + (size_t)(row0 + t) * LD_OAB + h * HD + 2 * lane) = pk2(ov[k].x * rs * w0 * siluf_(bflo(zw[k])), ov[k].y * rs * w1 * siluf_(bfhi(zw[k]))); }
    __syncthreads();
}
constexpr int CL_ST = 0, CL_VT = 1024, VT_LD = 136, CL_MX = 1024 + 128 * 136 * 2, MX_LD = 132;
DI void cmlp_unit(Frame& F, int l, int ck) {
    const int w = F.wave, lane = F.lane, row0 = 128 * ck;
    LAS unsigned char* lds = F.lds;
    const bf16* uv = (const bf16*)(F.ws + WS_UV); bf16* oab = (bf16*)(F.ws + WS_OAB);
    const float* lw = F.in[10] + l * DB; const float* lb = F.in[11] + l * DB; const float* bsp = F.in[13] + (size_t)l * NH * 128;
    const bf16* wsp = (const bf16*)(F.ws + WS_W + (size_t)l * W_LAYER + W_SP);
    const bool lastck = (ck & 15) == 15;
#pragma unroll 1
    for (int rb = 0; rb < 4; ++rb) {
        f32x4 v[4][4]; float sm[4], sq[4];
#pragma unroll
        for (int k = 0; k < 4; ++k) { const int row = row0 + 16 * w + 4 * rb + k; sm[k] = 0.f;
#pragma unroll
            for (int j = 0; j < 4; ++j) { const v2u u = *((const v2u*)(uv + (size_t)row * 2048 + 1024) + lane + 64 * j); v[k][j] = (f32x4){bflo(u.x), bfhi(u.x), bflo(u.y), bfhi(u.y)}; sm[k] += (v[k][j].x + v[k][j].y) + (v[k][j].z + v[k][j].w); } }
        wave_sum_n<4>(sm);
#pragma unroll
        for (int k = 0; k < 4; ++k) { const float mean = sm[k] * (1.0f / DB); sm[k] = mean; sq[k] = 0.f;
#pragma unroll
            for (int j = 0; j < 4; ++j) { v[k][j] = v[k][j] - mean; sq[k] += (v[k][j].x * v[k][j].x + v[k][j].y * v[k][j].y) + (v[k][j].z * v[k][j].z + v[k][j].w * v[k][j].w); } }
        wave_sum_n<4>(sq);
#pragma unroll
        for (int k = 0; k < 4; ++k) { const int i = 16 * w + 4 * rb + k; const float rstd = rsq_(sq[k] * (1.0f / DB) + 1e-5f);
            if (lane == 0) { ((LAS float*)(lds + CL_ST))[2 * i] = sm[k]; ((LAS float*)(lds + CL_ST))[2 * i + 1] = rstd; }
            if (lastck) { float* cvo = F.out + O_CVP + (((size_t)l * NB + (ck >> 4)) * 128 + i) * DB;
#pragma unroll
                for (int j = 0; j < 4; ++j) { const f32x4 ww = ((const f32x4*)lw)[lane + 64 * j], bb = ((const f32x4*)lb)[lane + 64 * j]; ((f32x4*)cvo)[lane + 64 * j] = v[k][j] * rstd * ww + bb; } } }
    }
    __syncthreads();
    const int r = lane & 31, hh = lane >> 5, nt = w & 3, mta = (w >> 2) ? 1 : 0, mtb = 3 - mta;
    const int erow = F.tid >> 2, eseg = F.tid & 3;
    unsigned va[8], vb[8];
#define CMLP_VLOAD(g_) do { const int ch_ = (g_) * 128 + 2 * lane; _Pragma("unroll") for (int pr = 0; pr < 8; ++pr) { const int j_ = 16 * w + 2 * pr; \
        va[pr] = *(const unsigned*)(uv + (size_t)(row0 + j_) * 2048 + 1024 + ch_); vb[pr] = *(const unsigned*)(uv + (size_t)(row0 + j_ + 1) * 2048 + 1024 + ch_); } } while (0)
    CMLP_VLOAD(0);
#pragma unroll 1
    for (int g = 0; g < 8; ++g) {
        const bf16* wg = wsp + (size_t)g * 128 * 128;
        bf16x8 wa[4], wb[8];
#pragma unroll
        for (int ks = 0; ks < 4; ++ks) wa[ks] = *(const bf16x8*)(wg + (size_t)(32 * mta + r) * 128 + 16 * ks + 8 * hh);
#pragma unroll
        for (int ks = 0; ks < 8; ++ks) wb[ks] = *(const bf16x8*)(wg + (size_t)(32 * mtb + r) * 128 + 16 * ks + 8 * hh);
        const size_t eoff = (size_t)(row0 + erow) * 2048 + g * 128 + eseg * 32;
        v4u uu[4];
#pragma unroll
        for (int q = 0; q < 4; ++q) uu[q] = *(const v4u*)(uv + eoff + q * 8);
        { const int ch = g * 128 + 2 * lane; const float w0 = lw[ch], w1 = lw[ch + 1], b0 = lb[ch], b1 = lb[ch + 1];
#pragma unroll
          for (int pr = 0; pr < 8; ++pr) { const int j = 16 * w + 2 * pr; const unsigned ua = va[pr], ub = vb[pr];
            const f32x4 st = *(const LAS f32x4*)(lds + CL_ST + j * 8);
            const float a0 = (bflo(ua) - st.x) * st.y * w0 + b0, a1 = (bfhi(ua) - st.x) * st.y * w1 + b1, c0 = (bflo(ub) - st.z) * st.w * w0 + b0, c1 = (bfhi(ub) - st.z) * st.w * w1 + b1;
            *(LAS unsigned*)(lds + CL_VT + ((2 * lane) * VT_LD + j) * 2) = pk2(a0, c0);
            *(LAS unsigned*)(lds + CL_VT + ((2 * lane + 1) * VT_LD + j) * 2) = pk2(a1, c1); } }
        if (g + 1 < 8) CMLP_VLOAD(g + 1);
        __syncthreads();
        f32x16 acc[2]; acc[0] = zero16(); acc[1] = zero16();
#pragma unroll
        for (int ks = 0; ks < 8; ++ks) {
            const bf16x8 bfr = lds_frag(lds + CL_VT + ((32 * nt + r) * VT_LD + 16 * ks + 8 * hh) * 2);
            if (ks < 4) acc[0] = MFMA32(wa[ks], bfr, acc[0]);
            acc[1] = MFMA32(wb[ks], bfr, acc[1]);
        }
#pragma unroll
        for (int t2 = 0; t2 < 2; ++t2) { const int mt = t2 ? mtb : mta;
#pragma unroll
            for (int reg = 0; reg < 16; ++reg) { const int i = 32 * mt + crow(reg, hh); *(LAS float*)(lds + CL_MX + (i * MX_LD + 32 * nt + r) * 4) = acc[t2][reg] + bsp[g * 128 + i]; } }
        __syncthreads();
#pragma unroll
        for (int q = 0; q < 4; ++q) { const f32x4 m0 = *(const LAS f32x4*)(lds + CL_MX + (erow * MX_LD + eseg * 32 + q * 8) * 4), m1 = *(const LAS f32x4*)(lds + CL_MX + (erow * MX_LD + eseg * 32 + q * 8 + 4) * 4);
            v4u o; o.x = pk2(bflo(uu[q].x) * m0.x, bfhi(uu[q].x) * m0.y); o.y = pk2(bflo(uu[q].y) * m0.z, bfhi(uu[q].y) * m0.w); o.z = pk2(bflo(uu[q].z) * m1.x, bfhi(uu[q].z) * m1.y); o.w = pk2(bflo(uu[q].w) * m1.z, bfhi(uu[q].w) * m1.w);
            *(v4u*)(oab + (size_t)(row0 + erow) * LD_OAB + 1024 + g * 128 + eseg * 32 + q * 8) = o; }
    }
#undef CMLP_VLOAD
    __syncthreads();
}
DI void cmlp_sample_unit(Frame& F, int l, int n, int jq) {
    const int lane = F.lane, row0 = TP + n * TS_;
    const bf16* uv = (const bf16*)(F.ws + WS_UV); bf16* oab = (bf16*)(F.ws + WS_OAB);
    const float* lw = F.in[10] + l * DB; const float* lb = F.in[11] + l * DB; const float* bsp = F.in[13] + (size_t)l * NH * 128; const float* wsp = F.in[12] + (size_t)l * NH * 128 * 128;
    v2u raw[8][4];
#pragma unroll
    for (int t = 0; t < 8; ++t)
#pragma unroll
        for (int j = 0; j < 4; ++j) raw[t][j] = *((const v2u*)(uv + (size_t)(row0 + t) * 2048 + 1024) + lane + 64 * j);
    v2u uu[8];
#pragma unroll
    for (int t = 0; t < 8; ++t) uu[t] = *(const v2u*)(uv + (size_t)(row0 + t) * 2048 + 4 * lane + 256 * jq);
    const int g = 2 * jq + (lane >> 5);
    float wm[8][8];
#pragma unroll
    for (int i = 0; i < 8; ++i)
#pragma unroll
        for (int jj = 0; jj <= i; ++jj) wm[i][jj] = wsp[((size_t)g * 128 + i) * 128 + jj];
    float sm[8], sq[8];
#pragma unroll
    for (int t = 0; t < 8; ++t) { sm[t] = 0.f;
#pragma unroll
        for (int j = 0; j < 4; ++j) sm[t] += (bflo(raw[t][j].x) + bfhi(raw[t][j].x)) + (bflo(raw[t][j].y) + bfhi(raw[t][j].y)); }
    wave_sum_n<8>(sm);
#pragma unroll
    for (int t = 0; t < 8; ++t) { const float mean = sm[t] * (1.0f / DB); sm[t] = mean; sq[t] = 0.f;
#pragma unroll
        for (int j = 0; j < 4; ++j) { const float a = bflo(raw[t][j].x) - mean, b2 = bfhi(raw[t][j].x) - mean, c = bflo(raw[t][j].y) - mean, d = bfhi(raw[t][j].y) - mean; sq[t] += (a * a + b2 * b2) + (c * c + d * d); } }
    wave_sum_n<8>(sq);
    const f32x4 ww = ((const f32x4*)lw)[lane + 64 * jq], bb = ((const f32x4*)lb)[lane + 64 * jq];
    f32x4 vn[8];
#pragma unroll
    for (int t = 0; t < 8; ++t) { const float rstd = rsq_(sq[t] * (1.0f / DB) + 1e-5f), mean = sm[t];
        f32x4 v;
        if (jq == 0) v = (f32x4){bflo(raw[t][0].x), bfhi(raw[t][0].x), bflo(raw[t][0].y), bfhi(raw[t][0].y)};
        else if (jq == 1) v = (f32x4){bflo(raw[t][1].x), bfhi(raw[t][1].x), bflo(raw[t][1].y), bfhi(raw[t][1].y)};
        else if (jq == 2) v = (f32x4){bflo(raw[t][2].x), bfhi(raw[t][2].x), bflo(raw[t][2].y), bfhi(raw[t][2].y)};
        else v = (f32x4){bflo(raw[t][3].x), bfhi(raw[t][3].x), bflo(raw[t][3].y), bfhi(raw[t][3].y)};
        vn[t] = (v - mean) * rstd * ww + bb;
        ((f32x4*)(F.out + O_CVS + (((size_t)l * NS + n) * TS_ + t) * DB))[lane + 64 * jq] = vn[t]; }
#pragma unroll
    for (int i = 0; i < 8; ++i) { f32x4 m = (f32x4){0.f, 0.f, 0.f, 0.f};
#pragma unroll
        for (int jj = 0; jj <= i; ++jj) m = m + vn[jj] * wm[i][jj];
        m = m + bsp[g * 128 + i];
        v2u o; o.x = pk2(bflo(uu[i].x) * m.x, bfhi(uu[i].x) * m.y); o.y = pk2(bflo(uu[i].y) * m.z, bfhi(uu[i].y) * m.w);
        *(v2u*)(oab + (size_t)(row0 + i) * LD_OAB + 1024 + 4 * lane + 256 * jq) = o; }
}
DI void d_phase(Frame& F, int l) {
    constexpr int NU = NS * NH, U_SB = 512;
    if (F.bid < NB * NH) { scan_unit(F, l, F.bid); return; }
    if (F.bid < NB * NH + 128) { const int cb = F.bid - NB * NH; cmlp_unit(F, l, cb);
        for (int ub = U_SB + 4 * cb; ub < NU; ub += 4 * 128) d_units_sample4(F, l, ub);
        if (l == 0) tr_range(F, I_L, I_L + WT_CM, cb * NWAVES + F.wave, 128 * NWAVES);
        return; }
    const int sb = F.bid - NB * NH - 128, nsb = F.G - NB * NH - 128;
    for (int ub = 4 * sb; ub < U_SB; ub += 4 * nsb) d_units_sample4(F, l, ub);
    const int gw = sb * NWAVES + F.wave, NGW = nsb * NWAVES;
    for (int u = gw; u < NS * 4; u += NGW) cmlp_sample_unit(F, l, u >> 2, u & 3);
    if (l == 0) { __syncthreads(); tr_range(F, I_L + WT_CM, 2 * I_L, gw, NGW); }
}
typedef float f32x4_ __attribute__((ext_vector_type(4)));
DI void tail_gemm(Frame& F, int kind, const bf16* A, const bf16* Bt, int K, int lda, int ldb) {
    const int w = F.wave, lane = F.lane, t = F.bid, idx = t >> 4, sub = t & 15;
    const int row0 = TP + 256 * (idx >> 2) + 64 * (sub >> 2), col0 = 256 * (idx & 3) + 64 * (sub & 3);
    const int kw = K >> 3, nks = kw >> 5, l15 = lane & 15, lq = lane >> 4;
    const bf16* ap = A + (size_t)(row0 + l15) * lda + w * kw + 8 * lq;
    const bf16* bp = Bt + (size_t)(col0 + l15) * ldb + w * kw + 8 * lq;
    f32x4_ acc[4][4];
#pragma unroll
    for (int mi = 0; mi < 4; ++mi)
#pragma unroll
        for (int ni = 0; ni < 4; ++ni) acc[mi][ni] = (f32x4_){0.f, 0.f, 0.f, 0.f};
#pragma unroll 1
    for (int k0 = 0; k0 < nks; k0 += 4) {
        bf16x8 fa[4][4], fb[4][4];
#pragma unroll
        for (int kk = 0; kk < 4; ++kk) { const int ko = (k0 + kk < nks) ? 32 * (k0 + kk) : 0;
#pragma unroll
            for (int q = 0; q < 4; ++q) { fa[kk][q] = *(const bf16x8*)(ap + (size_t)(16 * q) * lda + ko); fb[kk][q] = *(const bf16x8*)(bp + (size_t)(16 * q) * ldb + ko); } }
#pragma unroll
        for (int kk = 0; kk < 4; ++kk) { if (k0 + kk < nks) {
#pragma unroll
            for (int mi = 0; mi < 4; ++mi)
#pragma unroll
                for (int ni = 0; ni < 4; ++ni) acc[mi][ni] = __builtin_amdgcn_mfma_f32_16x16x32_bf16(fa[kk][mi], fb[kk][ni], acc[mi][ni], 0, 0, 0); } }
    }
    LAS float* pl = (LAS float*)(F.lds + w * 16384);
#pragma unroll
    for (int mi = 0; mi < 4; ++mi)
#pragma unroll
        for (int ni = 0; ni < 4; ++ni)
#pragma unroll
            for (int rg = 0; rg < 4; ++rg) pl[(16 * mi + 4 * lq + rg) * 64 + 16 * ni + l15] = acc[mi][ni][rg];
    __syncthreads();
    const int er = F.tid >> 3, ec = (F.tid & 7) * 8;
    f32x4_ s0[2], s1[2]; s0[0] = s0[1] = s1[0] = s1[1] = (f32x4_){0.f, 0.f, 0.f, 0.f};
#pragma unroll
    for (int ww = 0; ww < 8; ++ww) { const LAS f32x4_* p = (const LAS f32x4_*)(F.lds + ww * 16384 + (er * 64 + ec) * 4);
        if (ww < 4) { s0[0] = s0[0] + p[0]; s0[1] = s0[1] + p[1]; } else { s1[0] = s1[0] + p[0]; s1[1] = s1[1] + p[1]; } }
    float o[8];
    if (kind == 1) {
        const bf16* gt = (const bf16*)(F.ws + WS_GT) + (size_t)(row0 + er) * 2048 + col0 + ec;
        const v4u gaw = *(const v4u*)gt, gbw = *(const v4u*)(gt + 1024);
#pragma unroll
        for (int e = 0; e < 4; ++e) { const float a0 = bflo(gaw[e]), a1 = bfhi(gaw[e]), b0 = bflo(gbw[e]), b1 = bfhi(gbw[e]);
            o[2 * e] = sigmoidf_(a0) * s0[e >> 1][(2 * e) & 3] + sigmoidf_(b0) * s1[e >> 1][(2 * e) & 3];
            o[2 * e + 1] = sigmoidf_(a1) * s0[e >> 1][(2 * e + 1) & 3] + sigmoidf_(b1) * s1[e >> 1][(2 * e + 1) & 3]; }
    } else {
#pragma unroll
        for (int e = 0; e < 8; ++e) o[e] = s0[e >> 2][e & 3] + s1[e >> 2][e & 3];
    }
    bf16* dst = (bf16*)(F.ws + (kind == 1 ? WS_MERGED : WS_Y)) + (size_t)(row0 + er) * DM + col0 + ec;
    *(v4u*)dst = (v4u){pk2(o[0], o[1]), pk2(o[2], o[3]), pk2(o[4], o[5]), pk2(o[6], o[7])};
    __syncthreads();
}

#define XB_TMO      128
#define XB_XCNT(j)  (256  + 64 * (j))
#define XB_XSUB(j)  (1280 + 64 * (j))
#define XB_XGEN(j)  (2304 + 64 * (j))
#define XB_TOP      3328
#define XB_TOPGEN   3392
#define XCD_BAR_WORDS 3456
#define XB_SPIN_CAP (1u << 22)
__device__ __forceinline__ unsigned xb_ld(unsigned* p)              { return __hip_atomic_load(p, __ATOMIC_RELAXED, __HIP_MEMORY_SCOPE_AGENT); }
__device__ __forceinline__ unsigned xb_add(unsigned* p, unsigned v) { return __hip_atomic_fetch_add(p, v, __ATOMIC_RELAXED, __HIP_MEMORY_SCOPE_AGENT); }
__device__ __forceinline__ unsigned xb_xcc_id() { return (unsigned)__builtin_amdgcn_s_getreg((3 << 11) | 20) & 0xFu; }
#define XB_SPIN(cond, bar) do { unsigned _sp = 0; while (cond) { __builtin_amdgcn_s_sleep(1); \
    if ((++_sp & 255u) == 0u) { if (xb_ld(&(bar)[XB_TMO])) break; if (_sp > XB_SPIN_CAP) { atomicAdd(&(bar)[XB_TMO], 1u); break; } } } } while (0)
struct XcdBarrier { unsigned* bar; unsigned x; volatile LAS unsigned* st; };
__device__ __forceinline__ XcdBarrier xcd_barrier_post(unsigned* bar, volatile LAS unsigned* st) {
    XcdBarrier b; b.bar = bar; b.x = xb_xcc_id(); b.st = st;
    if (threadIdx.x == 0) (void)xb_add(&bar[XB_XCNT(b.x)], 1u);
    return b;
}
__device__ __forceinline__ void xcd_barrier_complete(unsigned* bar, unsigned x, unsigned& nloc, unsigned& nx) {
    const unsigned G = gridDim.x * gridDim.y * gridDim.z;
    unsigned sum, cnt, mine, sp = 0u;
    for (;;) {
        sum = 0u; cnt = 0u; mine = 0u;
#pragma unroll 1
        for (unsigned j = 0; j < 16; ++j) { const unsigned c = xb_ld(&bar[XB_XCNT(j)]); sum += c; cnt += (c > 0u) ? 1u : 0u; mine = (j == x) ? c : mine; }
        if (sum == G) break;
        __builtin_amdgcn_s_sleep(1);
        if ((++sp & 255u) == 0u) { if (xb_ld(&bar[XB_TMO])) break; if (sp > XB_SPIN_CAP) { atomicAdd(&bar[XB_TMO], 1u); break; } }
    }
    nloc = mine > 0u ? mine : 1u; nx = cnt > 0u ? cnt : 1u;
}
__device__ __forceinline__ void xcd_barrier(const XcdBarrier& b) {
    asm volatile("s_waitcnt vmcnt(0)" ::: "memory");
    __syncthreads();
    if (threadIdx.x == 0) {
        unsigned* bar = b.bar; asm volatile("" : "+s"(bar));
        __builtin_amdgcn_s_waitcnt(0);
        unsigned nloc = b.st[0], nx = b.st[1];
        if (nloc == 0u) { xcd_barrier_complete(bar, b.x, nloc, nx); b.st[0] = nloc; b.st[1] = nx; }
        const unsigned old = xb_add(&bar[XB_XSUB(b.x)], 1u);
        const unsigned gen = old / nloc;
        if (old + 1u == (gen + 1u) * nloc) {
            __builtin_amdgcn_fence(__ATOMIC_RELEASE, "agent");
            asm volatile("s_waitcnt vmcnt(0)" ::: "memory");
            const unsigned og = xb_add(&bar[XB_TOP], 1u);
            const unsigned tg = og / nx;
            if (og + 1u == (tg + 1u) * nx) xb_add(&bar[XB_TOPGEN], 1u);
            else XB_SPIN(xb_ld(&bar[XB_TOPGEN]) == tg, bar);
            __builtin_amdgcn_fence(__ATOMIC_ACQUIRE, "agent");
            xb_add(&bar[XB_XGEN(b.x)], 1u);
            asm volatile("s_waitcnt vmcnt(0)" ::: "memory");
        } else {
            XB_SPIN(xb_ld(&bar[XB_XGEN(b.x)]) == gen, bar);
            __builtin_amdgcn_fence(__ATOMIC_ACQUIRE, "agent");
            asm volatile("s_waitcnt vmcnt(0)" ::: "memory");
        }
    }
    __syncthreads();
}

constexpr int PH_PER_LAYER = 9, N_PHASES = 1 + DEPTH * PH_PER_LAYER;
__global__ void __launch_bounds__(NWAVES * 64, 2) mega_fwd(Args args) {
    extern __shared__ __attribute__((aligned(16))) unsigned char lds_raw[];
    Frame F; F.lds = (LAS unsigned char*)lds_raw; F.tid = threadIdx.x; F.lane = F.tid & 63; F.wave = __builtin_amdgcn_readfirstlane(F.tid >> 6);
    F.G = gridDim.x; F.bid = blockIdx.x; F.out = args.out; F.ws = args.ws;
#if MK_ONE_LAUNCH
    if (threadIdx.x < 16) ((LAS unsigned*)(F.lds + LDS_BYTES - 64))[threadIdx.x] = 0u;
    __syncthreads();
    const XcdBarrier xbar = xcd_barrier_post((unsigned*)(args.ws + WS_CTL) + 4096, (volatile LAS unsigned*)(F.lds + LDS_BYTES - 64));
#define SEAM(k) do { if ((k) + 1 < hi) xcd_barrier(xbar); } while (0)
#else
#define SEAM(k) do { } while (0)
#endif
#ifndef PH_MASK
#define PH_MASK 0x7ff
#endif
#define EN(j) ((PH_MASK >> (j)) & 1)
    int lo = args.ph_lo; const int hi = args.ph_hi;
    unsigned char* ws = args.ws;
    if (lo == 0) {
        { __attribute__((address_space(1))) unsigned char* w_ = (__attribute__((address_space(1))) unsigned char*)args.ws; asm volatile("" : "+s"(w_)); F.ws = (unsigned char*)w_; }
        if (EN(10)) { p0_weights(F); p0_rows(F); }
#if MK_ONE_LAUNCH
        if (hi > 1) cg::this_grid().sync();
#endif
        lo = 1;
    }
#pragma unroll 1
    for (int p = lo; p < hi; ++p) {
        { __attribute__((address_space(1))) unsigned char* w_ = (__attribute__((address_space(1))) unsigned char*)args.ws; __attribute__((address_space(1))) float* o_ = (__attribute__((address_space(1))) float*)args.out;
          int t_ = threadIdx.x; asm volatile("" : "+s"(w_), "+s"(o_), "+v"(t_)); ws = (unsigned char*)w_; F.ws = (unsigned char*)w_; F.out = (float*)o_;
          F.tid = t_; F.lane = t_ & 63; F.wave = __builtin_amdgcn_readfirstlane(t_ >> 6); }
        {
            const int l = (p - 1) / PH_PER_LAYER, j = (p - 1) % PH_PER_LAYER;
            int gk = -1;
#define REOPQ() do { __attribute__((address_space(1))) unsigned char* w__ = (__attribute__((address_space(1))) unsigned char*)args.ws; asm volatile("" : "+s"(w__)); F.ws = (unsigned char*)w__; ws = (unsigned char*)w__; } while (0)
            if (j == 0 || j == 3 || j == 4 || j == 6 || j == 7) gk = j;
            else if (j == 1) { REOPQ(); if (EN(1)) prep_phase(F, l); }
            else if (j == 2) { REOPQ(); if (EN(2)) d_phase(F, l); }
            else if (EN(5)) { REOPQ(); const bool r1 = (j == 5); rows_residual(F, (const bf16*)(ws + WS_Y), (r1 ? F.in[17] : F.in[21]) + l * DM, r1 && l == 0, !r1 && l == DEPTH - 1, r1 ? -1 : l + 1); }
            if (EN(0) && gk >= 0) {
                REOPQ(); unsigned char* wl = ws + WS_W + (size_t)l * W_LAYER;
                pg8::Gemm g; pg8::EpiAny E; E.mid_t = -1; E.ws = ws;
                if (gk == 0)      { g = pg8::Gemm{(const bf16*)(ws + WS_XB), (const bf16*)(wl + W_IN), TT, 8192, DM, DM, DM}; E.kind = 0; }
                else if (gk == 3) { g = pg8::Gemm{(const bf16*)(ws + WS_OAB), (const bf16*)(wl + W_PAB), TT, DM, 2048, LD_OAB, LD_PAB}; E.kind = 1; E.mid_t = 16; }
                else if (gk == 4) { g = pg8::Gemm{(const bf16*)(ws + WS_MERGED), (const bf16*)(wl + W_OUT), TT, DM, DM, DM, DM}; E.kind = 2; }
                else if (gk == 6) { g = pg8::Gemm{(const bf16*)(ws + WS_XB), (const bf16*)(wl + W_FIN), TT, 2 * DFF, DM, DM, DM}; E.kind = 3; }
                else              { g = pg8::Gemm{(const bf16*)(ws + WS_H), (const bf16*)(wl + W_FOUT), TT, DM, DFF, DFF, DFF}; E.kind = 2; }
                const bool n1k = (g.N == DM);
                if (n1k) g.M = TP;
                pg8::StaticOrder S; S.init(g.M, g.N, F.G, F.bid); S.pmaj = n1k ? 1 : 0;
                pg8::gemm_phase<pg8::EpiAny, pg8::StaticOrder, true, true>(F.lds, g, S, E);
                if (n1k) tail_gemm(F, E.kind, g.A, g.Bt, g.K, g.lda, g.ldb);
            }
        }
        SEAM(p);
    }
#undef SEAM
}

extern "C" void kernel_launch(void* const* d_in, const int* in_sizes, int n_in, void* d_out, int out_size, void* d_ws, size_t ws_size, hipStream_t stream) {
    static int grid = 0;
    if (grid == 0) {
        if (n_in != 22 || (size_t)out_size != O_END || ws_size < WS_END) { fprintf(stderr, "kernel_launch: unexpected shapes: n_in %d out %d (want %zu) ws %zu (need %zu)\n", n_in, out_size, (size_t)O_END, ws_size, (size_t)WS_END); grid = -1; return; }
        int dev = 0, cus = 0, per_cu = 0;
        if (hipGetDevice(&dev) != hipSuccess || hipDeviceGetAttribute(&cus, hipDeviceAttributeMultiprocessorCount, dev) != hipSuccess) { grid = -1; return; }
        if (hipFuncSetAttribute((const void*)mega_fwd, hipFuncAttributeMaxDynamicSharedMemorySize, LDS_BYTES) != hipSuccess) { fprintf(stderr, "kernel_launch: hipFuncSetAttribute failed\n"); grid = -1; return; }
        if (hipOccupancyMaxActiveBlocksPerMultiprocessor(&per_cu, (const void*)mega_fwd, NWAVES * 64, LDS_BYTES) != hipSuccess || per_cu < 1) { fprintf(stderr, "kernel_launch: occupancy query says %d\n", per_cu); per_cu = 1; }
        (void)hipGetLastError();
        grid = cus;
        if (grid != 256) { fprintf(stderr, "kernel_launch: this kernel is laid out for a 256-CU device (got %d)\n", grid); grid = -1; return; }
    }
    if (grid < 0) return;
    Args a{};
    for (int i = 0; i < 22; ++i) a.in[i] = (const float*)d_in[i];
    a.out = (float*)d_out; a.ws = (unsigned char*)d_ws;
#if MK_ONE_LAUNCH
    if (hipMemsetAsync((char*)d_ws + WS_CTL, 0, 64 * 1024, stream) != hipSuccess) { fprintf(stderr, "kernel_launch: memset failed\n"); return; }
    a.ph_lo = 0; a.ph_hi = N_PHASES;
    void* kargs[] = {&a};
    hipError_t e = hipLaunchCooperativeKernel((void*)mega_fwd, dim3(grid), dim3(NWAVES * 64), kargs, LDS_BYTES, stream);
    if (e != hipSuccess) fprintf(stderr, "cooperative launch failed: %s (grid %d)\n", hipGetErrorString(e), grid);
#else
    for (int p = 0; p < N_PHASES; ++p) { a.ph_lo = p; a.ph_hi = p + 1; hipLaunchKernelGGL(mega_fwd, dim3(grid), dim3(NWAVES * 64), LDS_BYTES, stream, a); }
#endif
}
```

Measured before the change: 2.303 ms.

## Batch many tweaks: new GELU approx, nontemporal IO, barrier and schedule changes

Bundles many unrelated changes into the fused layer kernel. It swaps the GELU polynomial for a cheaper erf approximation and adds nontemporal loads and stores on streaming tensors. It writes the FFN output to a separate Y buffer so the two residual passes fuse into one row pass, and reorders GEMM tiles and tail GEMMs so half the blocks start with the tail. It also defers part of the weight transposition to layer 1, overlaps the Wab load with p0 weight prep, and replaces the cooperative grid sync with the custom XCD barrier using buffer_inv in place of acquire fences. The aim is to cut memory traffic, barrier cost and idle time. It risks accuracy drift from the new GELU and memory-ordering bugs in the barrier.

```diff
diff --git a/kernel.hip b/kernel.hip
--- a/kernel.hip
+++ b/kernel.hip
@@ -1,8 +1,6 @@
 #include <hip/hip_runtime.h>
-#include <hip/hip_cooperative_groups.h>
 #include <cstdio>
 #include <cstdint>
-namespace cg = cooperative_groups;
 
 #ifndef MK_ONE_LAUNCH
 #define MK_ONE_LAUNCH 1
@@ -19,7 +17,7 @@
 constexpr size_t WS_CTL = 0, WS_AB = 1 * MiB, WS_RSTD = 3 * MiB, WS_EG = 3 * MiB + 512 * 1024, WS_W = 4 * MiB, W_LAYER = 41 * MiB;
 constexpr size_t W_IN = 0, W_PAB = 17 * MiB, W_OUT = 21 * MiB + 256 * 1024, W_FIN = 23 * MiB + 512 * 1024, W_FOUT = 35 * MiB + 256 * 1024, W_SP = 40 * MiB + 768 * 1024;
 constexpr size_t WS_A = 86 * MiB, WS_C = 188 * MiB, WS_D = 222 * MiB, WS_E = 290 * MiB, WS_REC = 358 * MiB, WS_QKVS = 502 * MiB, WS_END = 508 * MiB;
-constexpr size_t WS_QKVRAW = WS_A, WS_ORAW = WS_A, WS_H = WS_A, WS_Z = WS_C, WS_MERGED = WS_C, WS_UV = WS_D, WS_Y = WS_D, WS_GT = WS_E,
+constexpr size_t WS_QKVRAW = WS_A, WS_ORAW = WS_A, WS_H = WS_A, WS_Z = WS_C, WS_MERGED = WS_C, WS_UV = WS_D, WS_Y = WS_D, WS_GT = WS_E, Y2_OFF = 34 * MiB  ,
                  WS_XB = WS_REC, WS_OAB = WS_A;
 constexpr int REC_BYTES = 73728, R_WN = 0, R_QG = 16384, R_KGT = 32768, R_QK = 49152, R_U = 57344, REC_FRAG_BYTES = 57344;
 constexpr int LDS_BYTES = 163840;
@@ -45,6 +43,8 @@
     __host__ __device__ bool next(int i, Unit& u) const {
         if (pmaj) {
             if (i > 0 || c >= 256) return false; const int x = c & 7, slot = c >> 3; u.pm = (slot >> 2) * 8 + x; u.pn = slot & 3; u.qm = 15; return true; }
+        { const int full = nwg / G, rem = nwg - full * G;
+          if (rem > 0 && 2 * rem == G && ((c >> 3) & 1)) { if (i > full) return false; i = (i == 0) ? full : i - 1; } }
         long L = (long)i * G + c; u.qm = 15;
         { const int full = nwg / G, rem = nwg - full * G;
           if (rem > 0 && i == full) {
@@ -62,13 +62,12 @@
 __device__ __forceinline__ unsigned cvt_pk_bf16(float lo, float hi) { unsigned r; asm volatile("v_cvt_pk_bf16_f32 %0, %1, %2" : "=v"(r) : "v"(lo), "v"(hi)); return r; }
 typedef float f32x2 __attribute__((ext_vector_type(2)));
 __device__ __forceinline__ f32x2 gelu_pk(f32x2 v) {
-    const f32x2 av = __builtin_elementwise_abs(v), d = av * 0.2316418882f + 1.0f;
-    f32x2 t; t.x = __builtin_amdgcn_rcpf(d.x); t.y = __builtin_amdgcn_rcpf(d.y);
-    f32x2 q = t * 0.5307027145f + (-0.7265760135f); q = q * t + 0.7107068705f; q = q * t + (-0.142248368f); q = q * t + 0.127414796f; q = q * t;
-    const f32x2 s = (v * v) * (-0.72134752044f);
-    f32x2 e; e.x = __builtin_amdgcn_exp2f(s.x); e.y = __builtin_amdgcn_exp2f(s.y);
-    const f32x2 m = v * (q * e), r = v - m;
-    f32x2 o; o.x = v.x < 0.f ? m.x : r.x; o.y = v.y < 0.f ? m.y : r.y; return o;
+    const f32x2 av = __builtin_elementwise_abs(v);
+    f32x2 p = av * 5.6212998061e-06f + 5.1055209042e-05f; p = p * av + 3.9686136006e-05f; p = p * av + 3.4227392171e-03f; p = p * av + 2.2076997906e-02f; p = p * av + 5.2075162530e-02f; p = p * av + 1.0442737341e+00f;
+    p = p * p; p = p * p; p = p * p; p = p * p;
+    f32x2 r; r.x = __builtin_amdgcn_rcpf(p.x); r.y = __builtin_amdgcn_rcpf(p.y);
+    f32x2 mx; mx.x = __builtin_fmaxf(v.x, 0.f); mx.y = __builtin_fmaxf(v.y, 0.f);
+    return mx - av * r;
 }
 __device__ __forceinline__ float sigm(float x) { return __builtin_amdgcn_rcpf(1.0f + __expf(-x)); }
 __device__ __forceinline__ float bf2f(unsigned short u) { return __uint_as_float((unsigned)u << 16); }
@@ -111,7 +110,7 @@
 #pragma unroll
             for (int m = 0; m < 4; ++m) { const bf16_t* gp = GT + (size_t)(row0 + ai * HALF + m * 16) * 2048 + col0;
 #pragma unroll
-                for (int bj = 0; bj < 2; ++bj) { ga[m][bj] = *(const u32x4*)(gp + bj * HALF); gb[m][bj] = *(const u32x4*)(gp + 1024 + bj * HALF); } }
+                for (int bj = 0; bj < 2; ++bj) { ga[m][bj] = __builtin_nontemporal_load((const u32x4*)(gp + bj * HALF)); gb[m][bj] = *(const u32x4*)(gp + 1024 + bj * HALF); } }
 #pragma unroll
             for (int m = 0; m < 4; ++m)
 #pragma unroll
@@ -133,7 +132,7 @@
 #pragma unroll
             for (int m = 0; m < 4; ++m)
 #pragma unroll
-                for (int bj = 0; bj < 2; ++bj) gb[m][bj] = *(const u32x4*)(GT + (size_t)(row0 + ai * HALF + m * 16) * 2048 + 1024 + col0 + bj * HALF);
+                for (int bj = 0; bj < 2; ++bj) gb[m][bj] = __builtin_nontemporal_load((const u32x4*)(GT + (size_t)(row0 + ai * HALF + m * 16) * 2048 + 1024 + col0 + bj * HALF));
 #pragma unroll
             for (int m = 0; m < 4; ++m) { const int row = row0 + ai * HALF + m * 16; bf16_t* rowp = O + (size_t)row * 1024 + col0;
 #pragma unroll
@@ -186,10 +185,10 @@
 struct EpiAny {
     static constexpr bool PERM = true, AFTER_DRAIN = false; static constexpr int MID_T = 1;
     int kind, mid_t;
-    unsigned char* ws;
+    unsigned char* ws; size_t yoff;
     __device__ __forceinline__ void mid(f32x4 (&acc)[2][2][4][2], const Unit& u, int wr, int wc, int fr, int fq) const { EpiMerge{ws}.mid(acc, u, wr, wc, fr, fq); }
     __device__ __forceinline__ void operator()(const f32x4 (&acc)[2][2][4][2], const Unit& u, int wr, int wc, int fr, int fq) const {
-        if (kind == 0) EpiProj{ws}(acc, u, wr, wc, fr, fq); else if (kind == 1) EpiMerge{ws}(acc, u, wr, wc, fr, fq); else if (kind == 2) EpiF32{ws}(acc, u, wr, wc, fr, fq); else EpiSwiglu{ws}(acc, u, wr, wc, fr, fq);
+        if (kind == 0) EpiProj{ws}(acc, u, wr, wc, fr, fq); else if (kind == 1) EpiMerge{ws}(acc, u, wr, wc, fr, fq); else if (kind == 2) EpiF32{ws + yoff}(acc, u, wr, wc, fr, fq); else EpiSwiglu{ws}(acc, u, wr, wc, fr, fq);
     }
 };
 
@@ -346,6 +345,25 @@
 template <int N> DI void wave_sum_n(float (&v)[N]) {
     wave_sum_step<N, 1>(v); wave_sum_step<N, 2>(v); wave_sum_step<N, 4>(v); wave_sum_step<N, 8>(v); wave_sum_step<N, 16>(v); wave_sum_step<N, 32>(v);
 }
+DI float wave_sum8t(const float (&v)[8], int lane) {
+    const bool b0 = (lane & 1) != 0, b1 = (lane & 2) != 0, b2 = (lane & 4) != 0;
+    float a[4], b[2];
+#pragma unroll
+    for (int k = 0; k < 4; ++k) { const float send = b0 ? v[k] : v[k + 4], keep = b0 ? v[k + 4] : v[k]; a[k] = keep + shx<1>(send); }
+#pragma unroll
+    for (int k = 0; k < 2; ++k) { const float send = b1 ? a[k] : a[k + 2], keep = b1 ? a[k + 2] : a[k]; b[k] = keep + shx<2>(send); }
+    const float send = b2 ? b[0] : b[1], keep = b2 ? b[1] : b[0];
+    float c = keep + shx<4>(send);
+    c += shx<8>(c); c += shx<16>(c); c += shx<32>(c);
+    return c;
+}
+DI float wave_scan_incl(float v) {
+#define DPP_ADD_(ctrl, rmask) v += __builtin_bit_cast(float, __builtin_amdgcn_update_dpp(0, __builtin_bit_cast(int, v), (ctrl), (rmask), 0xf, false))
+    DPP_ADD_(0x111, 0xf); DPP_ADD_(0x112, 0xf); DPP_ADD_(0x114, 0xf); DPP_ADD_(0x118, 0xf); DPP_ADD_(0x142, 0xa); DPP_ADD_(0x143, 0xc);
+#undef DPP_ADD_
+    return v;
+}
+DI float lane_bcast(float v, int l) { return __builtin_bit_cast(float, __builtin_amdgcn_readlane(__builtin_bit_cast(int, v), l)); }
 DI float sigmoidf_(float x) { return __builtin_amdgcn_rcpf(1.0f + __expf(-x)); }
 DI float siluf_(float x) { return x * __builtin_amdgcn_rcpf(1.0f + __expf(-x)); }
 DI float rsq_(float x) { return __builtin_amdgcn_rsqf(x); }
@@ -359,22 +377,27 @@
 struct Frame { LAS unsigned char* lds; int tid, lane, wave, G, bid; KIn in; float* out; unsigned char* ws; };
 
 struct TrDesc { const float* W; const float* scale; bf16* WT; int ldsrc, k0, c0, ldk, n0, koff; };
-DI void tr_load(const TrDesc& d, float (&wv_)[32], float (&sc_)[32], int lane) {
-#pragma unroll
-    for (int i = 0; i < 32; ++i) { const int kk = 2 * i + (lane >> 5); wv_[i] = d.W[(size_t)(d.k0 + kk) * d.ldsrc + d.c0 + (lane & 31)]; sc_[i] = d.scale ? d.scale[d.k0 + kk] : 1.0f; }
-}
-DI void tr_store(const TrDesc& d, const float (&wv_)[32], const float (&sc_)[32], LAS float* scr, int lane) {
-#pragma unroll
-    for (int i = 0; i < 32; ++i) { const int kk = 2 * i + (lane >> 5); scr[kk * 33 + (lane & 31)] = wv_[i] * sc_[i]; }
+DI void tr_load(const TrDesc& d, float (&wv_)[32], float (&sc_)[8], int lane) {
+#pragma unroll
+    for (int i = 0; i < 32; ++i) { const int kk = 2 * i + (lane >> 5); wv_[i] = d.W[(size_t)(d.k0 + kk) * d.ldsrc + d.c0 + (lane & 31)]; }
+    if (d.scale) { const f32x4 s0 = *(const f32x4*)(d.scale + d.k0 + 8 * (lane & 7)), s1 = *(const f32x4*)(d.scale + d.k0 + 8 * (lane & 7) + 4);
+        sc_[0] = s0.x; sc_[1] = s0.y; sc_[2] = s0.z; sc_[3] = s0.w; sc_[4] = s1.x; sc_[5] = s1.y; sc_[6] = s1.z; sc_[7] = s1.w; }
+    else {
+#pragma unroll
+        for (int j = 0; j < 8; ++j) sc_[j] = 1.0f; }
+}
+DI void tr_store(const TrDesc& d, const float (&wv_)[32], const float (&sc_)[8], LAS float* scr, int lane, bool nts) {
+#pragma unroll
+    for (int i = 0; i < 32; ++i) { const int kk = 2 * i + (lane >> 5); scr[kk * 33 + (lane & 31)] = wv_[i]; }
     LDS_WAIT(); asm volatile("" ::: "memory");
     const int c = lane & 7;
 #pragma unroll
     for (int j = 0; j < 4; ++j) { const int n = (lane >> 3) + 8 * j; const LAS float* s = scr + (8 * c) * 33 + n;
-        v4u o; o.x = pk2(s[0 * 33], s[1 * 33]); o.y = pk2(s[2 * 33], s[3 * 33]); o.z = pk2(s[4 * 33], s[5 * 33]); o.w = pk2(s[6 * 33], s[7 * 33]);
-        *(v4u*)(d.WT + (size_t)(d.n0 + n) * d.ldk + d.koff + d.k0 + 8 * c) = o; }
+        v4u o; o.x = pk2(s[0 * 33] * sc_[0], s[1 * 33] * sc_[1]); o.y = pk2(s[2 * 33] * sc_[2], s[3 * 33] * sc_[3]); o.z = pk2(s[4 * 33] * sc_[4], s[5 * 33] * sc_[5]); o.w = pk2(s[6 * 33] * sc_[6], s[7 * 33] * sc_[7]);
+        v4u* wp_ = (v4u*)(d.WT + (size_t)(d.n0 + n) * d.ldk + d.koff + d.k0 + 8 * c); if (nts) __builtin_nontemporal_store(o, wp_); else *wp_ = o; }
     LDS_WAIT(); asm volatile("" ::: "memory");
 }
-constexpr int I_IN = 16 * 256, I_P = 16 * 32, I_FI = 16 * 176, I_FO = 44 * 32, I_L = I_IN + 3 * I_P + I_FI + I_FO, WT_CM = 3072;
+constexpr int I_IN = 16 * 256, I_P = 16 * 32, I_FI = 16 * 176, I_FO = 44 * 32, I_L = I_IN + 3 * I_P + I_FI + I_FO, WT_CM = 1920, WT_DEFER = 2560;
 DI TrDesc tr_decode(Frame& F, int it) {
     const int l = it / I_L; int r = it % I_L; unsigned char* wl = F.ws + WS_W + (size_t)l * W_LAYER; TrDesc d;
     if (r < I_IN) { const int kb = r / 256, nb = r % 256, n0 = 32 * nb, c0 = n0 + (n0 >= 4096 ? 16 : 0);
@@ -390,16 +413,18 @@
     LAS float* scr = (LAS float*)(F.lds + F.wave * 16384);
     const int it0 = first + idx;
     if (it0 < last) {
-        float wa[32], sa[32], wb[32], sb[32];
+        float wa[32], sa[8], wb[32], sb[8];
         TrDesc d0 = tr_decode(F, it0); tr_load(d0, wa, sa, F.lane);
 #pragma unroll 1
         for (int it = it0; it < last; it += cnt) {
             const bool hn = it + cnt < last;
             TrDesc d1 = d0; if (hn) { d1 = tr_decode(F, it + cnt); tr_load(d1, wb, sb, F.lane); }
-            tr_store(d0, wa, sa, scr, F.lane);
+            tr_store(d0, wa, sa, scr, F.lane, it >= I_L);
             d0 = d1;
 #pragma unroll
-            for (int i = 0; i < 32; ++i) { wa[i] = wb[i]; sa[i] = sb[i]; }
+            for (int i = 0; i < 32; ++i) wa[i] = wb[i];
+#pragma unroll
+            for (int i = 0; i < 8; ++i) sa[i] = sb[i];
         }
     }
 }
@@ -410,15 +435,20 @@
 }
 
 constexpr int WAB_LDB = 2064, WAB_LO = 16 * WAB_LDB;
+DI void wab_issue(Frame& F, int lab, float (&a_)[32], float (&b_)[32]) {
+    const float* wp = F.in[5] + (size_t)lab * DM * DIN + 4096; const float* nw = F.in[4] + lab * DM;
+#pragma unroll
+    for (int j = 0; j < 32; ++j) { const int i = F.tid + j * (NWAVES * 64), c = i & 15, k = i >> 4; a_[j] = wp[(size_t)k * DIN + c]; b_[j] = nw[k]; }
+}
+DI void wab_commit(Frame& F, const float (&a_)[32], const float (&b_)[32]) {
+    __syncthreads();
+#pragma unroll
+    for (int j = 0; j < 32; ++j) { const int i = F.tid + j * (NWAVES * 64), c = i & 15, k = i >> 4; const float w = a_[j] * b_[j]; const unsigned hi = f2bf(w); const float lo = w - bflo(hi);
+        *(LAS unsigned short*)(F.lds + c * WAB_LDB + 2 * k) = (unsigned short)hi; *(LAS unsigned short*)(F.lds + WAB_LO + c * WAB_LDB + 2 * k) = (unsigned short)f2bf(lo); }
+    __syncthreads();
+}
 DI void load_wab_lds(Frame& F, int lab) {
-    __syncthreads();
-    { const float* wp = F.in[5] + (size_t)lab * DM * DIN + 4096; const float* nw = F.in[4] + lab * DM; float a_[32], b_[32];
-#pragma unroll
-      for (int j = 0; j < 32; ++j) { const int i = F.tid + j * (NWAVES * 64), c = i & 15, k = i >> 4; a_[j] = wp[(size_t)k * DIN + c]; b_[j] = nw[k]; }
-#pragma unroll
-      for (int j = 0; j < 32; ++j) { const int i = F.tid + j * (NWAVES * 64), c = i & 15, k = i >> 4; const float w = a_[j] * b_[j]; const unsigned hi = f2bf(w); const float lo = w - bflo(hi);
-          *(LAS unsigned short*)(F.lds + c * WAB_LDB + 2 * k) = (unsigned short)hi; *(LAS unsigned short*)(F.lds + WAB_LO + c * WAB_LDB + 2 * k) = (unsigned short)f2bf(lo); } }
-    __syncthreads();
+    float a_[32], b_[32]; wab_issue(F, lab, a_, b_); wab_commit(F, a_, b_);
 }
 DI void ab_tile(Frame& F, int lab, int t) {
     const int lane = F.lane, r = lane & 15, kg = lane >> 4;
@@ -464,11 +494,10 @@
 #pragma unroll
     for (int k = 0; k < RB; ++k) { const float* xr = (row[k] < TP) ? F.in[0] + (size_t)row[k] * DM : F.in[1] + (size_t)(row[k] - TP) * DM;
 #pragma unroll
-        for (int j = 0; j < 4; ++j) v[k][j] = ((const f32x4*)xr)[F.lane + 64 * j]; }
+        for (int j = 0; j < 4; ++j) v[k][j] = __builtin_nontemporal_load(((const f32x4*)xr) + F.lane + 64 * j); }
     rowprep(F, v, row, ok, 0);
 }
 DI void p0_rows(Frame& F) {
-    load_wab_lds(F, 0);
     const int slot = F.wave * F.G + F.bid, NGW = F.G * NWAVES;
     for (int t = slot; t < TT / 16; t += NGW) {
 #pragma unroll 1
@@ -479,32 +508,47 @@
         ab_tile(F, 0, t);
     }
 }
-DI void rows_batch(Frame& F, const bf16* Y, const f32x4 (&ww)[4], bool x_from_in, bool fin, int lab, const int (&row)[RB], const bool (&ok)[RB]) {
+DI f32x4 unpk4_(v2u w) { return (f32x4){bflo(w.x), bfhi(w.x), bflo(w.y), bfhi(w.y)}; }
+DI void rows_batch(Frame& F, const bf16* Y, const f32x4 (&ww)[4], const bf16* Y0, const f32x4 (&w0)[4], bool x_from_in, bool fin, bool wr, int lab, const int (&row)[RB], const bool (&ok)[RB]) {
     f32x4 x[RB][4]; float s[RB];
     {
-        f32x4 y[RB][4];
+        v2u yw[RB][4], y0w[RB][4];
 #pragma unroll
         for (int k = 0; k < RB; ++k) {
             const float* xr = x_from_in ? ((row[k] < TP) ? F.in[0] + (size_t)row[k] * DM : F.in[1] + (size_t)(row[k] - TP) * DM) : F.out + (size_t)row[k] * DM;
-            s[k] = 0.f;
-#pragma unroll
-            for (int j = 0; j < 4; ++j) { const v2u yw = ((const v2u*)(Y + (size_t)row[k] * DM))[F.lane + 64 * j]; y[k][j] = (f32x4){bflo(yw.x), bfhi(yw.x), bflo(yw.y), bfhi(yw.y)}; x[k][j] = ((const f32x4*)xr)[F.lane + 64 * j];
-                s[k] += (y[k][j].x * y[k][j].x + y[k][j].y * y[k][j].y) + (y[k][j].z * y[k][j].z + y[k][j].w * y[k][j].w); } }
+#pragma unroll
+            for (int j = 0; j < 4; ++j) { yw[k][j] = __builtin_nontemporal_load(((const v2u*)(Y + (size_t)row[k] * DM)) + F.lane + 64 * j); if (Y0) y0w[k][j] = __builtin_nontemporal_load(((const v2u*)(Y0 + (size_t)row[k] * DM)) + F.lane + 64 * j);
+                x[k][j] = __builtin_nontemporal_load(((const f32x4*)xr) + F.lane + 64 * j); } }
+        if (Y0) {
+#pragma unroll
+            for (int k = 0; k < RB; ++k) { s[k] = 0.f;
+#pragma unroll
+                for (int j = 0; j < 4; ++j) { const f32x4 y = unpk4_(y0w[k][j]); s[k] += (y.x * y.x + y.y * y.y) + (y.z * y.z + y.w * y.w); } }
+            wave_sum_n<RB>(s);
+#pragma unroll
+            for (int k = 0; k < RB; ++k) { const float ry = rsq_(s[k] * (1.0f / DM) + 1e-6f);
+#pragma unroll
+                for (int j = 0; j < 4; ++j) x[k][j] = x[k][j] + unpk4_(y0w[k][j]) * ry * w0[j]; }
+        }
+#pragma unroll
+        for (int k = 0; k < RB; ++k) { s[k] = 0.f;
+#pragma unroll
+            for (int j = 0; j < 4; ++j) { const f32x4 y = unpk4_(yw[k][j]); s[k] += (y.x * y.x + y.y * y.y) + (y.z * y.z + y.w * y.w); } }
         wave_sum_n<RB>(s);
 #pragma unroll
         for (int k = 0; k < RB; ++k) { const float ry = rsq_(s[k] * (1.0f / DM) + 1e-6f);
 #pragma unroll
-            for (int j = 0; j < 4; ++j) { x[k][j] = x[k][j] + y[k][j] * ry * ww[j]; if (ok[k]) ((f32x4*)(F.out + (size_t)row[k] * DM))[F.lane + 64 * j] = x[k][j]; } }
+            for (int j = 0; j < 4; ++j) { x[k][j] = x[k][j] + unpk4_(yw[k][j]) * ry * ww[j]; if (wr && ok[k]) __builtin_nontemporal_store(x[k][j], ((f32x4*)(F.out + (size_t)row[k] * DM)) + F.lane + 64 * j); } }
     }
     if (!fin) rowprep(F, x, row, ok, lab);
 }
-DI void rows_residual(Frame& F, const bf16* Y, const float* w, bool x_from_in, bool fin, int lab) {
+DI void rows_residual(Frame& F, const bf16* Y, const float* w, const bf16* Y0, const float* w0p, bool x_from_in, bool fin, bool wr, int lab) {
     const bool tilemaj = !fin && lab >= 0;
     if (tilemaj) load_wab_lds(F, lab);
     const int gw = F.bid * NWAVES + F.wave, NGW = F.G * NWAVES;
-    f32x4 ww[4];
-#pragma unroll
-    for (int j = 0; j < 4; ++j) ww[j] = ((const f32x4*)w)[F.lane + 64 * j];
+    f32x4 ww[4], w0[4];
+#pragma unroll
+    for (int j = 0; j < 4; ++j) { ww[j] = ((const f32x4*)w)[F.lane + 64 * j]; w0[j] = ((const f32x4*)w0p)[F.lane + 64 * j]; }
     if (tilemaj) {
         const int slot = F.wave * F.G + F.bid;
         for (int t = slot; t < TT / 16; t += NGW) {
@@ -512,14 +556,14 @@
             for (int it = 0; it < 4; ++it) { int row[RB]; bool ok[RB];
 #pragma unroll
                 for (int k = 0; k < RB; ++k) { row[k] = 16 * t + 4 * it + k; ok[k] = true; }
-                rows_batch(F, Y, ww, x_from_in, fin, lab, row, ok); }
+                rows_batch(F, Y, ww, Y0, w0, x_from_in, fin, wr, lab, row, ok); }
             ab_tile(F, lab, t);
         }
     } else {
         for (int base = gw; base < TT; base += NGW * RB) { int row[RB]; bool ok[RB];
 #pragma unroll
             for (int k = 0; k < RB; ++k) { const int r = base + k * NGW; ok[k] = r < TT; row[k] = ok[k] ? r : base; }
-            rows_batch(F, Y, ww, x_from_in, fin, lab, row, ok); }
+            rows_batch(F, Y, ww, Y0, w0, x_from_in, fin, wr, lab, row, ok); }
     }
 }
 
@@ -545,25 +589,24 @@
         const int srow = it / 3, part = it - 3 * srow, row = TP + srow, seq = srow / TS_, t = srow % TS_;
         const float* sc = scin + ((size_t)l * NS + seq) * 3 * DCONV;
         float* sco = F.out + O_SCS + ((size_t)l * NS + seq) * 3 * DCONV;
-#pragma unroll 1
-        for (int s0 = 0; s0 < 8; s0 += 4) {
-            unsigned xw[4][4]; f32x2_ sv[4][4], wv[4][4];
+        { constexpr int s0 = 0;
+            unsigned xw[4][8]; f32x2_ sv[4][8], wv[4][8];
 #pragma unroll
             for (int i = 0; i < 4; ++i) { const int tt = t - 3 + i, si = (t + i) < 3 ? (t + i) : 2;
 #pragma unroll
-                for (int sg = 0; sg < 4; ++sg) { const int ch = part * 1024 + (s0 + sg) * 128 + 2 * lane;
+                for (int sg = 0; sg < 8; ++sg) { const int ch = part * 1024 + (s0 + sg) * 128 + 2 * lane;
                     xw[i][sg] = *(const unsigned*)(raw + (size_t)(tt >= 0 ? row - 3 + i : row) * DCONV + ch);
                     sv[i][sg] = *(const f32x2_*)(sc + (size_t)si * DCONV + ch); wv[i][sg] = *(const f32x2_*)(cw + i * DCONV + ch); } }
-            float a0[4], a1[4], ss[4];
-#pragma unroll
-            for (int sg = 0; sg < 4; ++sg) { a0[sg] = 0.f; a1[sg] = 0.f;
+            float a0[8], a1[8], ss[8];
+#pragma unroll
+            for (int sg = 0; sg < 8; ++sg) { a0[sg] = 0.f; a1[sg] = 0.f;
 #pragma unroll
                 for (int i = 0; i < 4; ++i) { const int tt = t - 3 + i; const float x0 = tt >= 0 ? bflo(xw[i][sg]) : sv[i][sg].x, x1 = tt >= 0 ? bfhi(xw[i][sg]) : sv[i][sg].y; a0[sg] += wv[i][sg].x * x0; a1[sg] += wv[i][sg].y * x1; }
                 if (t >= TS_ - 3) { const int ch = part * 1024 + (s0 + sg) * 128 + 2 * lane; *(f32x2_*)(sco + (size_t)(t - (TS_ - 3)) * DCONV + ch) = (f32x2_){bflo(xw[3][sg]), bfhi(xw[3][sg])}; }
                 a0[sg] = siluf_(a0[sg]); a1[sg] = siluf_(a1[sg]); ss[sg] = a0[sg] * a0[sg] + a1[sg] * a1[sg]; }
-            if (part < 2) wave_sum_n<4>(ss);
-#pragma unroll
-            for (int sg = 0; sg < 4; ++sg) { const float scl = (part < 2) ? rsq_(ss[sg] + 1e-6f) * (part == 0 ? 0.08838834764831845f : 1.0f) : 1.0f;
+            if (part < 2) wave_sum_n<8>(ss);
+#pragma unroll
+            for (int sg = 0; sg < 8; ++sg) { const float scl = (part < 2) ? rsq_(ss[sg] + 1e-6f) * (part == 0 ? 0.08838834764831845f : 1.0f) : 1.0f;
                 *(unsigned*)(qc + (size_t)srow * DCONV + part * 1024 + (s0 + sg) * 128 + 2 * lane) = pk2(a0[sg] * scl, a1[sg] * scl); }
         }
     }
@@ -574,7 +617,7 @@
 DI bf16x8 lds_frag(const LAS unsigned char* p) { return *(const LAS bf16x8*)p; }
 DI bf16x8 lds_frag_perm(const LAS unsigned char* p) {
     const s16x4 lo = *(const LAS s16x4*)p, hi = *(const LAS s16x4*)(p + 16); return __builtin_shufflevector(lo, hi, 0, 1, 2, 3, 4, 5, 6, 7); }
-struct PrepIn { unsigned xr[3][11]; float gl, bl; };
+struct PrepIn { unsigned xr[3][11]; unsigned xv0[11]; float gl, bl; };
 DI void prep_load(Frame& F, int unit, PrepIn& pi) {
     const int c = unit & 31, h = (unit >> 5) & 7, b = unit >> 8, row0 = b * SEQ + 64 * c, i0 = 8 * F.wave, cp = F.lane;
     const bf16* raw = (const bf16*)(F.ws + WS_QKVRAW); const float* ab = (const float*)(F.ws + WS_AB);
@@ -583,6 +626,9 @@
     for (int a = 0; a < 3; ++a) { const int col = a * 1024 + h * HD + 2 * cp;
 #pragma unroll
         for (int ii = 0; ii < 11; ++ii) { const int tt = 64 * c + i0 - 3 + ii; pi.xr[a][ii] = *(const unsigned*)(raw + (size_t)(tt >= 0 ? row0 + i0 - 3 + ii : row0) * DCONV + col); } }
+    if (F.wave == 5) { const int col = 2 * 1024 + h * HD + 2 * cp;
+#pragma unroll
+        for (int ii = 0; ii < 11; ++ii) { const int tt = 64 * c - 3 + ii; pi.xv0[ii] = *(const unsigned*)(raw + (size_t)(tt >= 0 ? row0 - 3 + ii : row0) * DCONV + col); } }
 }
 DI void prep_s1(Frame& F, int l, int unit, PrepIn& pi, int next_unit, int rtoff) {
     const int c = unit & 31, h = (unit >> 5) & 7, b = unit >> 8;
@@ -593,52 +639,55 @@
     const float* cw = F.in[6] + (size_t)l * 4 * DCONV;
     const float gl = pi.gl, bl = pi.bl;
     float gc = gl;
-#pragma unroll
-    for (int o = 1; o < 64; o <<= 1) { const float t = __shfl_up(gc, o); if (lane >= o) gc += t; }
-    const float glast = __shfl(gc, 63);
+    gc = wave_scan_incl(gc);
+    const float glast = lane_bcast(gc, 63);
+    const float eg_ = __expf(gc), dg_ = __expf(glast - gc), be_ = bl * eg_;
     if (w == 0) { ((LAS float*)(lds + PL_G))[lane] = gc; ((LAS float*)(lds + PL_G))[64 + lane] = bl; if (lane == 0) ((float*)(F.ws + WS_EG))[unit] = __expf(glast); }
     {
-        const int cp = lane, i0 = 8 * w;
-#pragma unroll
-        for (int a = 0; a < 3; ++a) {
-            const int col = a * 1024 + h * HD + 2 * cp; float x[11][2];
-#pragma unroll
-            for (int ii = 0; ii < 11; ++ii) { const int tt = 64 * c + i0 - 3 + ii; x[ii][0] = tt >= 0 ? bflo(pi.xr[a][ii]) : 0.f; x[ii][1] = tt >= 0 ? bfhi(pi.xr[a][ii]) : 0.f; }
-            float wv[4][2];
-#pragma unroll
-            for (int i = 0; i < 4; ++i) { const f32x2_ t2 = *(const f32x2_*)(cw + i * DCONV + col); wv[i][0] = t2.x; wv[i][1] = t2.y; }
+        const int cp = lane;
+#pragma unroll
+        for (int ps = 0; ps < 4; ++ps) {
+            const int a = (ps < 3) ? ps : 2;
+            if (!((ps < 2) || (ps == 2 && w != 0) || (ps == 3 && w == 5))) continue;
+            const int i0 = (ps == 3) ? 0 : 8 * w;
+            const unsigned (&xs)[11] = (ps == 3) ? pi.xv0 : pi.xr[a];
+            const int col = a * 1024 + h * HD + 2 * cp; f32x2_ x[11];
+#pragma unroll
+            for (int ii = 0; ii < 11; ++ii) { x[ii].x = bflo(xs[ii]); x[ii].y = bfhi(xs[ii]); }
+            if (c == 0 && i0 == 0) { x[0] = (f32x2_){0.f, 0.f}; x[1] = (f32x2_){0.f, 0.f}; x[2] = (f32x2_){0.f, 0.f}; }
+            f32x2_ wv[4];
+#pragma unroll
+            for (int i = 0; i < 4; ++i) wv[i] = *(const f32x2_*)(cw + i * DCONV + col);
             if (c == 31 && w == 7) {
                 float* sco = F.out + O_SCP + ((size_t)l * NB + b) * 3 * DCONV + col;
 #pragma unroll
-                for (int j = 0; j < 3; ++j) { sco[(size_t)j * DCONV] = x[8 + j][0]; sco[(size_t)j * DCONV + 1] = x[8 + j][1]; }
+                for (int j = 0; j < 3; ++j) { sco[(size_t)j * DCONV] = x[8 + j].x; sco[(size_t)j * DCONV + 1] = x[8 + j].y; }
             }
             float y[8][2];
 #pragma unroll
-            for (int rr = 0; rr < 8; ++rr)
-#pragma unroll
-                for (int e = 0; e < 2; ++e) { float acc = 0.f;
-#pragma unroll
-                    for (int i = 0; i < 4; ++i) acc += wv[i][e] * x[rr + i][e];
-                    y[rr][e] = siluf_(acc); }
+            for (int rr = 0; rr < 8; ++rr) { f32x2_ acc = wv[0] * x[rr];
+#pragma unroll
+                for (int i = 1; i < 4; ++i) acc = wv[i] * x[rr + i] + acc;
+                y[rr][0] = siluf_(acc.x); y[rr][1] = siluf_(acc.y); }
             if (a < 2) {
                 float ssq[8];
 #pragma unroll
                 for (int rr = 0; rr < 8; ++rr) ssq[rr] = y[rr][0] * y[rr][0] + y[rr][1] * y[rr][1];
-                wave_sum_n<8>(ssq);
-#pragma unroll
-                for (int rr = 0; rr < 8; ++rr) { const float sc = rsq_(ssq[rr] + 1e-6f) * (a == 0 ? 0.08838834764831845f : 1.0f); y[rr][0] *= sc; y[rr][1] *= sc; }
+                const float scv = rsq_(wave_sum8t(ssq, lane) + 1e-6f) * (a == 0 ? 0.08838834764831845f : 1.0f);
+#pragma unroll
+                for (int rr = 0; rr < 8; ++rr) { const float sc = lane_bcast(scv, (rr >> 2) + 2 * ((rr >> 1) & 1) + 4 * (rr & 1)); const f32x2_ t2 = (f32x2_){y[rr][0], y[rr][1]} * sc; y[rr][0] = t2.x; y[rr][1] = t2.y; }
             }
             if (a == 0) {
 #pragma unroll
-                for (int rr = 0; rr < 8; ++rr) { const int i = i0 + rr; const float ei = __expf(__shfl(gc, i0 + rr));
+                for (int rr = 0; rr < 8; ++rr) { const int i = i0 + rr; const float ei = lane_bcast(eg_, i0 + rr);
                     *(LAS unsigned*)(lds + PL_QS + (i * KN_LD + 2 * cp) * 2) = pk2(y[rr][0], y[rr][1]);
                     const int dk = 2 * cp, fidx = (((i >> 5) * 4 + (dk >> 5)) * 2 + ((dk >> 4) & 1)), ln = (i & 31) + 32 * ((dk >> 2) & 1), el = ((dk >> 3) & 1) * 4 + (dk & 3);
                     *(unsigned*)(rec + R_QG + fidx * 1024 + ln * 16 + el * 2) = pk2(y[rr][0] * ei, y[rr][1] * ei); }
             } else {
                 unsigned r0[4], r1[4];
 #pragma unroll
-                for (int rr = 0; rr < 8; ++rr) { const float bi_ = __shfl(bl, i0 + rr); const float f = (a == 1) ? bi_ * __expf(__shfl(gc, i0 + rr)) : bi_; const unsigned p0 = f2bf(y[rr][0] * f), p1 = f2bf(y[rr][1] * f);
-                    if (rr & 1) { r0[rr >> 1] |= p0 << 16; r1[rr >> 1] |= p1 << 16; } else { r0[rr >> 1] = p0; r1[rr >> 1] = p1; } }
+                for (int q = 0; q < 4; ++q) { const float fa_ = (a == 1) ? lane_bcast(be_, i0 + 2 * q) : lane_bcast(bl, i0 + 2 * q), fb_ = (a == 1) ? lane_bcast(be_, i0 + 2 * q + 1) : lane_bcast(bl, i0 + 2 * q + 1);
+                    r0[q] = pk2(y[2 * q][0] * fa_, y[2 * q + 1][0] * fb_); r1[q] = pk2(y[2 * q][1] * fa_, y[2 * q + 1][1] * fb_); }
                 const int n0 = (a == 1 ? 128 : 0) + 2 * cp;
                 *(LAS v4u*)(lds + PL_RT + rtoff + (n0 * RT_LD + i0) * 2) = (v4u){r0[0], r0[1], r0[2], r0[3]};
                 *(LAS v4u*)(lds + PL_RT + rtoff + ((n0 + 1) * RT_LD + i0) * 2) = (v4u){r1[0], r1[1], r1[2], r1[3]};
@@ -647,7 +696,7 @@
                     for (int rr = 0; rr < 8; ++rr) *(LAS unsigned*)(lds + PL_KN + ((i0 + rr) * KN_LD + 2 * cp) * 2) = pk2(y[rr][0], y[rr][1]);
                     float d[8];
 #pragma unroll
-                    for (int rr = 0; rr < 8; ++rr) d[rr] = __expf(glast - __shfl(gc, i0 + rr));
+                    for (int rr = 0; rr < 8; ++rr) d[rr] = lane_bcast(dg_, i0 + rr);
 #pragma unroll
                     for (int e = 0; e < 2; ++e) { const int dk = 2 * cp + e; const int fidx = ((dk >> 5) * 2 + (i0 >> 5)) * 2 + ((i0 >> 4) & 1), el = ((i0 >> 3) & 1) * 4;
                         *(v2u*)(rec + R_KGT + fidx * 1024 + ((dk & 31)) * 16 + el * 2) = (v2u){pk2(y[0][e] * d[0], y[1][e] * d[1]), pk2(y[2][e] * d[2], y[3][e] * d[3])};
@@ -685,31 +734,52 @@
             unsigned char* dst = rec + R_QK + (size_t)((tb * 2 + ta) * 2) * 1024 + ln_ * 16;
             *(bf16x8*)dst = pack_lo(acc); *(bf16x8*)(dst + 1024) = pack_hi(acc);
         }
-    } else if (w == 6) {
-        const bf16x8 z = {0, 0, 0, 0, 0, 0, 0, 0}; unsigned char* dst = rec + R_QK + (size_t)((0 * 2 + 1) * 2) * 1024 + lane * 16; *(bf16x8*)dst = z; *(bf16x8*)(dst + 1024) = z;
-    }
-}
+    }
+}
+constexpr int PL_PI = 140800, PI_LD = 40;
+DI bf16x8 cvt8_(f32x4 a, f32x4 b) { const f32x8 v = __builtin_shufflevector(a, b, 0, 1, 2, 3, 4, 5, 6, 7); return __builtin_bit_cast(bf16x8, __builtin_convertvector(v, bfv8)); }
 DI void prep_s34(Frame& F) {
-    const int w = 0, lane = F.lane, r = lane & 31, hh = lane >> 5; LAS unsigned char* lds = F.lds;
+    const int w = 0; LAS unsigned char* lds = F.lds;
     if (w == 0) {
-        const int bsel = hh, cc = r; float T[32];
-        const LAS float* arow = (const LAS float*)(lds + PL_AF) + (32 * bsel) * AF_LD + 32 * bsel;
-#pragma unroll
-        for (int i = 0; i < 32; ++i) { float acc = (i == cc) ? 1.f : 0.f;
-#pragma unroll
-            for (int q = 0; q < (i + 3) / 4; ++q) { const f32x4 a4 = *(const LAS f32x4*)(arow + i * AF_LD + 4 * q);
-#pragma unroll
-                for (int e = 0; e < 4; ++e) if (4 * q + e < i) acc -= a4[e] * T[4 * q + e]; }
-            T[i] = acc; if ((i & 1) == 1) asm volatile("" ::: "memory"); }
-#pragma unroll
-        for (int i = 0; i < 32; ++i) { *(LAS unsigned short*)(lds + PL_T + ((32 * bsel + i) * T_LD + 32 * bsel + cc) * 2) = (unsigned short)f2bf(T[i]);
-            if (bsel == 0) *(LAS unsigned short*)(lds + PL_T + (i * T_LD + 32 + cc) * 2) = 0; }
-        if (bsel == 0) {
-#pragma unroll
-            for (int q = 0; q < 4; ++q) *(LAS v4u*)(lds + PL_T0T + (cc * T0T_LD + 8 * q) * 2) = (v4u){pk2s(T[8 * q], T[8 * q + 1]), pk2s(T[8 * q + 2], T[8 * q + 3]), pk2s(T[8 * q + 4], T[8 * q + 5]), pk2s(T[8 * q + 6], T[8 * q + 7])}; }
+        int ln_ = F.lane; asm volatile("" : "+v"(ln_)); const int r = ln_ & 31, hh = ln_ >> 5;
+        f32x16 P[2], R[2]; bf16x8 L0[2], L1[2];
+#pragma unroll
+        for (int b = 0; b < 2; ++b) { const LAS float* ab = (const LAS float*)(lds + PL_AF) + (32 * b) * AF_LD + 32 * b;
+#pragma unroll
+            for (int reg = 0; reg < 16; ++reg) { const float v = ab[crow(reg, hh) * AF_LD + r]; P[b][reg] = v; R[b][reg] = ((crow(reg, hh) == r) ? 1.f : 0.f) - v; }
+            const LAS float* ar = ab + r * AF_LD + 4 * hh;
+            const f32x4 a0 = *(const LAS f32x4*)ar, a1 = *(const LAS f32x4*)(ar + 8), a2 = *(const LAS f32x4*)(ar + 16), a3 = *(const LAS f32x4*)(ar + 24);
+            L0[b] = cvt8_(a0, a1); L1[b] = cvt8_(a2, a3); }
+#pragma unroll
+        for (int j = 1; j <= 4; ++j) {
+#pragma unroll
+            for (int b = 0; b < 2; ++b) { const bf16x8 pl = pack_lo(P[b]), ph = pack_hi(P[b]);
+                f32x16 z = zero16(); z = MFMA32(L0[b], pl, z); z = MFMA32(L1[b], ph, z); P[b] = z; }
+#pragma unroll
+            for (int b = 0; b < 2; ++b) { LAS unsigned char* img = lds + PL_PI + b * (32 * PI_LD * 2) + r * 2;
+#pragma unroll
+                for (int reg = 0; reg < 16; reg += 2) { const unsigned pw = pg8::cvt_pk_bf16(P[b][reg], P[b][reg + 1]);
+                    *(LAS unsigned short*)(img + crow(reg, hh) * (PI_LD * 2)) = (unsigned short)pw; *(LAS unsigned short*)(img + crow(reg + 1, hh) * (PI_LD * 2)) = (unsigned short)(pw >> 16); } }
+            asm volatile("" ::: "memory");
+#pragma unroll
+            for (int b = 0; b < 2; ++b) { const LAS unsigned char* ip = lds + PL_PI + b * (32 * PI_LD * 2) + (r * PI_LD + 4 * hh) * 2;
+                L0[b] = lds_frag_perm(ip); L1[b] = lds_frag_perm(ip + 32);
+                const bf16x8 rl = pack_lo(R[b]), rh = pack_hi(R[b]);
+                R[b] = MFMA32(L0[b], rl, R[b]); R[b] = MFMA32(L1[b], rh, R[b]); }
+            asm volatile("" ::: "memory");
+        }
+#pragma unroll
+        for (int b = 0; b < 2; ++b) { LAS unsigned char* tp = lds + PL_T + ((32 * b) * T_LD + 32 * b + r) * 2;
+#pragma unroll
+            for (int reg = 0; reg < 16; reg += 2) { const unsigned pw = pg8::cvt_pk_bf16(R[b][reg], R[b][reg + 1]);
+                *(LAS unsigned short*)(tp + crow(reg, hh) * (T_LD * 2)) = (unsigned short)pw; *(LAS unsigned short*)(tp + crow(reg + 1, hh) * (T_LD * 2)) = (unsigned short)(pw >> 16); } }
+        { LAS v4u* zp = (LAS v4u*)(lds + PL_T + ((ln_ >> 1) * T_LD + 32 + 16 * (ln_ & 1)) * 2); zp[0] = (v4u){0u, 0u, 0u, 0u}; zp[1] = (v4u){0u, 0u, 0u, 0u}; }
+#pragma unroll
+        for (int g = 0; g < 4; ++g) *(LAS v2u*)(lds + PL_T0T + (r * T0T_LD + 8 * g + 4 * hh) * 2) = (v2u){pg8::cvt_pk_bf16(R[0][4 * g], R[0][4 * g + 1]), pg8::cvt_pk_bf16(R[0][4 * g + 2], R[0][4 * g + 3])};
+        asm volatile("" ::: "memory");
     }
     if (w == 0) {
-        int ln_ = lane; asm volatile("" : "+v"(ln_)); const int r = ln_ & 31, hh = ln_ >> 5;
+        int ln_ = F.lane; asm volatile("" : "+v"(ln_)); const int r = ln_ & 31, hh = ln_ >> 5;
         f32x16 P = zero16();
 #pragma unroll
         for (int s2 = 0; s2 < 2; ++s2) P = MFMA32(lds_frag(lds + PL_AB + (r * AB_LD + 16 * s2 + 8 * hh) * 2), lds_frag(lds + PL_T0T + (r * T0T_LD + 16 * s2 + 8 * hh) * 2), P);
@@ -797,7 +867,8 @@
 #pragma unroll
     for (int k = 0; k < 4; ++k) S[k] = zero16();
 #define SCAN_DMA(cidx, buf) do { const unsigned char* src_ = rec0 + (size_t)(cidx) * REC_BYTES; _Pragma("unroll") for (int it_ = 0; it_ < 7; ++it_) \
-        __builtin_amdgcn_global_load_lds((const unsigned*)(src_ + (it_ * 8 + w) * 1024 + lane * 16), (LAS unsigned*)(lds + (buf) * REC_FRAG_BYTES + (it_ * 8 + w) * 1024), 16, 0, 0); } while (0)
+        if (!(it_ == 6 && (w == 2 || w == 3)))   \
+        __builtin_amdgcn_global_load_lds((const unsigned*)(src_ + (it_ * 8 + w) * 1024 + lane * 16), (LAS unsigned*)(lds + (buf) * REC_FRAG_BYTES + (it_ * 8 + w) * 1024), 16, 0, 2); } while (0)
     SCAN_DMA(0, 0);
     v4u pf[4];
     if (F.tid < HD) ((LAS float*)(lds + SC_DNW))[F.tid] = F.in[9][l * HD + F.tid];
@@ -807,7 +878,7 @@
     }
 #pragma unroll 1
     for (int c = 0; c < 32; ++c) {
-        asm volatile("s_waitcnt vmcnt(0)" ::: "memory");
+        if (w < 4 || c < 2) asm volatile("s_waitcnt vmcnt(0)" ::: "memory"); else asm volatile("s_waitcnt vmcnt(4)" ::: "memory");
         __syncthreads();
         if (w < 4) {
             f32x16 vn[2];
@@ -869,10 +940,13 @@
 #pragma unroll
                 for (int reg = 0; reg < 16; reg += 2) { const unsigned pw = pk2(o[mt][reg], o[mt][reg + 1]); *(LAS unsigned short*)(ob + (32 * mt + crow(reg, hh)) * (OB_LD * 2)) = (unsigned short)pw; *(LAS unsigned short*)(ob + (32 * mt + crow(reg + 1, hh)) * (OB_LD * 2)) = (unsigned short)(pw >> 16); }
         } else {
+            v4u zn[4];
+#pragma unroll
+            for (int q = 0; q < 4; ++q) zn[q] = *(const v4u*)(zbase + (size_t)(64 * c) * DM + q * 8);
             if (c + 1 < 32) SCAN_DMA(c + 1, (c + 1) & 1);
             if (c > 0) scan_finish(F, l, b, h, c - 1, lds + SC_OB + ((c - 1) & 1) * OB_BYTES, pf, t4);
 #pragma unroll
-            for (int q = 0; q < 4; ++q) pf[q] = *(const v4u*)(zbase + (size_t)(64 * c) * DM + q * 8);
+            for (int q = 0; q < 4; ++q) pf[q] = zn[q];
         }
     }
 #undef SCAN_DMA
@@ -905,7 +979,7 @@
         f32x2_ S[64];
         { const float* s0 = F.in[2] + (((size_t)l * NS + seq) * NH + h) * HD * HD + dv;
 #pragma unroll
-          for (int k = 0; k < 64; ++k) { S[k].x = s0[(size_t)(2 * k) * HD]; S[k].y = s0[(size_t)(2 * k + 1) * HD]; } }
+          for (int k = 0; k < 64; ++k) { S[k].x = __builtin_nontemporal_load(&s0[(size_t)(2 * k) * HD]); S[k].y = __builtin_nontemporal_load(&s0[(size_t)(2 * k + 1) * HD]); } }
 #pragma unroll 1
         for (int t = 0; t < TS_; ++t) {
             float g = gt[0], beta = bt[0], vt = vv[0];
@@ -928,7 +1002,7 @@
         }
         float* so = F.out + O_SDS + (((size_t)l * NS + seq) * NH + h) * HD * HD + dv;
 #pragma unroll
-        for (int k = 0; k < 64; ++k) { so[(size_t)(2 * k) * HD] = S[k].x; so[(size_t)(2 * k + 1) * HD] = S[k].y; }
+        for (int k = 0; k < 64; ++k) { __builtin_nontemporal_store(S[k].x, &so[(size_t)(2 * k) * HD]); __builtin_nontemporal_store(S[k].y, &so[(size_t)(2 * k + 1) * HD]); }
     }
     __syncthreads();
     const bf16* z = (const bf16*)(F.ws + WS_Z); bf16* oab = (bf16*)(F.ws + WS_OAB); const float* dnw = F.in[9] + l * HD;
@@ -968,7 +1042,7 @@
             if (lane == 0) { ((LAS float*)(lds + CL_ST))[2 * i] = sm[k]; ((LAS float*)(lds + CL_ST))[2 * i + 1] = rstd; }
             if (lastck) { float* cvo = F.out + O_CVP + (((size_t)l * NB + (ck >> 4)) * 128 + i) * DB;
 #pragma unroll
-                for (int j = 0; j < 4; ++j) { const f32x4 ww = ((const f32x4*)lw)[lane + 64 * j], bb = ((const f32x4*)lb)[lane + 64 * j]; ((f32x4*)cvo)[lane + 64 * j] = v[k][j] * rstd * ww + bb; } } }
+                for (int j = 0; j < 4; ++j) { const f32x4 ww = ((const f32x4*)lw)[lane + 64 * j], bb = ((const f32x4*)lb)[lane + 64 * j]; __builtin_nontemporal_store(v[k][j] * rstd * ww + bb, ((f32x4*)cvo) + lane + 64 * j); } } }
     }
     __syncthreads();
     const int r = lane & 31, hh = lane >> 5, nt = w & 3, mta = (w >> 2) ? 1 : 0, mtb = 3 - mta;
@@ -1077,10 +1151,11 @@
     for (int ub = 4 * sb; ub < U_SB; ub += 4 * nsb) d_units_sample4(F, l, ub);
     const int gw = sb * NWAVES + F.wave, NGW = nsb * NWAVES;
     for (int u = gw; u < NS * 4; u += NGW) cmlp_sample_unit(F, l, u >> 2, u & 3);
-    if (l == 0) { __syncthreads(); tr_range(F, I_L + WT_CM, 2 * I_L, gw, NGW); }
+    if (l == 0) { __syncthreads(); tr_range(F, I_L + WT_CM, 2 * I_L - WT_DEFER, gw, NGW); }
+    else if (l == 1) { __syncthreads(); tr_range(F, 2 * I_L - WT_DEFER, 2 * I_L, gw, NGW); }
 }
 typedef float f32x4_ __attribute__((ext_vector_type(4)));
-DI void tail_gemm(Frame& F, int kind, const bf16* A, const bf16* Bt, int K, int lda, int ldb) {
+DI void tail_gemm(Frame& F, int kind, const bf16* A, const bf16* Bt, int K, int lda, int ldb, size_t yoff) {
     const int w = F.wave, lane = F.lane, t = F.bid, idx = t >> 4, sub = t & 15;
     const int row0 = TP + 256 * (idx >> 2) + 64 * (sub >> 2), col0 = 256 * (idx & 3) + 64 * (sub & 3);
     const int kw = K >> 3, nks = kw >> 5, l15 = lane & 15, lq = lane >> 4;
@@ -1130,7 +1205,7 @@
 #pragma unroll
         for (int e = 0; e < 8; ++e) o[e] = s0[e >> 2][e & 3] + s1[e >> 2][e & 3];
     }
-    bf16* dst = (bf16*)(F.ws + (kind == 1 ? WS_MERGED : WS_Y)) + (size_t)(row0 + er) * DM + col0 + ec;
+    bf16* dst = (bf16*)(F.ws + (kind == 1 ? WS_MERGED : WS_Y + yoff)) + (size_t)(row0 + er) * DM + col0 + ec;
     *(v4u*)dst = (v4u){pk2(o[0], o[1]), pk2(o[2], o[3]), pk2(o[4], o[5]), pk2(o[6], o[7])};
     __syncthreads();
 }
@@ -1175,6 +1250,7 @@
         __builtin_amdgcn_s_waitcnt(0);
         unsigned nloc = b.st[0], nx = b.st[1];
         if (nloc == 0u) { xcd_barrier_complete(bar, b.x, nloc, nx); b.st[0] = nloc; b.st[1] = nx; }
+        asm volatile("buffer_inv sc1" ::: "memory");
         const unsigned old = xb_add(&bar[XB_XSUB(b.x)], 1u);
         const unsigned gen = old / nloc;
         if (old + 1u == (gen + 1u) * nloc) {
@@ -1184,12 +1260,11 @@
             const unsigned tg = og / nx;
             if (og + 1u == (tg + 1u) * nx) xb_add(&bar[XB_TOPGEN], 1u);
             else XB_SPIN(xb_ld(&bar[XB_TOPGEN]) == tg, bar);
-            __builtin_amdgcn_fence(__ATOMIC_ACQUIRE, "agent");
+            asm volatile("" ::: "memory");
             xb_add(&bar[XB_XGEN(b.x)], 1u);
             asm volatile("s_waitcnt vmcnt(0)" ::: "memory");
         } else {
             XB_SPIN(xb_ld(&bar[XB_XGEN(b.x)]) == gen, bar);
-            __builtin_amdgcn_fence(__ATOMIC_ACQUIRE, "agent");
             asm volatile("s_waitcnt vmcnt(0)" ::: "memory");
         }
     }
@@ -1217,9 +1292,9 @@
     unsigned char* ws = args.ws;
     if (lo == 0) {
         { __attribute__((address_space(1))) unsigned char* w_ = (__attribute__((address_space(1))) unsigned char*)args.ws; asm volatile("" : "+s"(w_)); F.ws = (unsigned char*)w_; }
-        if (EN(10)) { p0_weights(F); p0_rows(F); }
+        if (EN(10)) { float a_[32], b_[32]; wab_issue(F, 0, a_, b_); p0_weights(F); wab_commit(F, a_, b_); p0_rows(F); }
 #if MK_ONE_LAUNCH
-        if (hi > 1) cg::this_grid().sync();
+        if (hi > 1) xcd_barrier(xbar);
 #endif
         lo = 1;
     }
@@ -1235,20 +1310,23 @@
             if (j == 0 || j == 3 || j == 4 || j == 6 || j == 7) gk = j;
             else if (j == 1) { REOPQ(); if (EN(1)) prep_phase(F, l); }
             else if (j == 2) { REOPQ(); if (EN(2)) d_phase(F, l); }
-            else if (EN(5)) { REOPQ(); const bool r1 = (j == 5); rows_residual(F, (const bf16*)(ws + WS_Y), (r1 ? F.in[17] : F.in[21]) + l * DM, r1 && l == 0, !r1 && l == DEPTH - 1, r1 ? -1 : l + 1); }
+            else if (EN(5)) { REOPQ(); const bool r1 = (j == 5); rows_residual(F, (const bf16*)(ws + WS_Y + (r1 ? 0 : Y2_OFF)), (r1 ? F.in[17] : F.in[21]) + l * DM, r1 ? (const bf16*)nullptr : (const bf16*)(ws + WS_Y), F.in[17] + l * DM,
+                                                                                         l == 0, !r1 && l == DEPTH - 1, !r1, r1 ? -1 : l + 1); }
             if (EN(0) && gk >= 0) {
                 REOPQ(); unsigned char* wl = ws + WS_W + (size_t)l * W_LAYER;
-                pg8::Gemm g; pg8::EpiAny E; E.mid_t = -1; E.ws = ws;
+                pg8::Gemm g; pg8::EpiAny E; E.mid_t = -1; E.ws = ws; E.yoff = 0;
                 if (gk == 0)      { g = pg8::Gemm{(const bf16*)(ws + WS_XB), (const bf16*)(wl + W_IN), TT, 8192, DM, DM, DM}; E.kind = 0; }
                 else if (gk == 3) { g = pg8::Gemm{(const bf16*)(ws + WS_OAB), (const bf16*)(wl + W_PAB), TT, DM, 2048, LD_OAB, LD_PAB}; E.kind = 1; E.mid_t = 16; }
                 else if (gk == 4) { g = pg8::Gemm{(const bf16*)(ws + WS_MERGED), (const bf16*)(wl + W_OUT), TT, DM, DM, DM, DM}; E.kind = 2; }
                 else if (gk == 6) { g = pg8::Gemm{(const bf16*)(ws + WS_XB), (const bf16*)(wl + W_FIN), TT, 2 * DFF, DM, DM, DM}; E.kind = 3; }
-                else              { g = pg8::Gemm{(const bf16*)(ws + WS_H), (const bf16*)(wl + W_FOUT), TT, DM, DFF, DFF, DFF}; E.kind = 2; }
+                else              { g = pg8::Gemm{(const bf16*)(ws + WS_H), (const bf16*)(wl + W_FOUT), TT, DM, DFF, DFF, DFF}; E.kind = 2; E.yoff = Y2_OFF; }
                 const bool n1k = (g.N == DM);
                 if (n1k) g.M = TP;
                 pg8::StaticOrder S; S.init(g.M, g.N, F.G, F.bid); S.pmaj = n1k ? 1 : 0;
+                const bool tf = n1k && ((F.bid >> 3) & 1);
+                if (tf) tail_gemm(F, E.kind, g.A, g.Bt, g.K, g.lda, g.ldb, E.yoff);
                 pg8::gemm_phase<pg8::EpiAny, pg8::StaticOrder, true, true>(F.lds, g, S, E);
-                if (n1k) tail_gemm(F, E.kind, g.A, g.Bt, g.K, g.lda, g.ldb);
+                if (n1k && !tf) tail_gemm(F, E.kind, g.A, g.Bt, g.K, g.lda, g.ldb, E.yoff);
             }
         }
         SEAM(p);
```

Result: faster. 2.086 ms (-9.4%).
